# Performance work log

Measured on AMD Instinct MI355X. Metric: run time of the kernel, lower is better.

Reference implementation:

```python
"""Hybrid streaming-encoder residual block (DEPTH layers) with two parallel linear-attention mixers.

Per layer:
  h = RMSNorm(x)
  one combined input projection of h -> Gated DeltaNet q/k/v/z/beta/a | GLA q/k/v/r/low-rank gate | two branch gates
  branch A: Gated DeltaNet (short causal conv + SiLU on q/k/v, L2-normed q/k, per-head decay, chunked delta rule)
  branch B: GLA (low-rank data-dependent per-key-channel decay, chunked)
  m = sigmoid(gA) * (oA @ P_A) + sigmoid(gB) * (oB @ P_B);  x = x + m @ W_out
  x = x + ConvGLU(RMSNorm(x))  (gate path passes a width-3 causal depthwise conv before SiLU)
Final RMSNorm.

Inputs: x (BATCH, SEQ, D_MODEL) float32 plus per-layer parameters stacked on a leading DEPTH axis.
Output: (BATCH, SEQ, D_MODEL).
"""
import math
import jax, jax.numpy as jnp
from jax import lax
import numpy as np

D_MODEL = 4096
BATCH = 4
SEQ = 2048
DEPTH = 1

CHUNK = 64
DN_HEADS = 16
DN_DK = 128
DN_DV = 128
DN_CONV = 4
DN_KEY = DN_HEADS * DN_DK
DN_VAL = DN_HEADS * DN_DV
DN_QKV = 2 * DN_KEY + DN_VAL
GLA_HEADS = 8
GLA_DK = 128
GLA_DV = 256
GLA_KEY = GLA_HEADS * GLA_DK
GLA_VAL = GLA_HEADS * GLA_DV
GLA_RANK = 16
GLA_TAU = 16
GLA_BLOCK = 16
D_FF = 11008
FFN_CONV = 3
EPS = 1e-6
IN_SIZES = (DN_QKV, DN_VAL, DN_HEADS, DN_HEADS, GLA_KEY, GLA_KEY, GLA_VAL, GLA_VAL, GLA_RANK, D_MODEL, D_MODEL)
IN_COLS = DN_QKV + DN_VAL + 2 * DN_HEADS + 2 * GLA_KEY + 2 * GLA_VAL + GLA_RANK + 2 * D_MODEL


def rms_norm(x, w):
    xf = x.astype(jnp.float32)
    y = xf * lax.rsqrt(jnp.mean(xf * xf, axis=-1, keepdims=True) + EPS)
    return (y * w.astype(jnp.float32)).astype(x.dtype)


def gated_rms_norm(o, w, z):
    of = o.astype(jnp.float32)
    y = of * lax.rsqrt(jnp.mean(of * of, axis=-1, keepdims=True) + EPS)
    return y * w.astype(jnp.float32) * jax.nn.silu(z.astype(jnp.float32))


def l2_norm(x):
    return x * lax.rsqrt(jnp.sum(x * x, axis=-1, keepdims=True) + EPS)


def causal_dwconv(x, w):
    K = w.shape[0]
    T = x.shape[1]
    xp = jnp.pad(x, ((0, 0), (K - 1, 0), (0, 0)))
    y = xp[:, 0:T, :] * w[0]
    for i in range(1, K):
        y = y + xp[:, i:i + T, :] * w[i]
    return y


def gated_deltanet_chunked(q, k, v, beta, g):
    Bsz, T, H, dk = q.shape
    dv = v.shape[-1]
    N = T // CHUNK

    def chunks(t):
        return t.reshape(Bsz, N, CHUNK, H, t.shape[-1]).transpose(1, 0, 3, 2, 4)

    q = chunks(q) * (DN_DK ** -0.5)
    k = chunks(k)
    v = chunks(v)
    beta = chunks(beta[..., None])[..., 0]
    g = chunks(g[..., None])[..., 0]
    b = jnp.cumsum(g, axis=-1)
    tril = jnp.tril(jnp.ones((CHUNK, CHUNK), bool))
    decay = jnp.exp(jnp.where(tril, b[..., :, None] - b[..., None, :], -jnp.inf))
    k_beta = k * beta[..., None]
    a = jnp.einsum('nbhid,nbhjd->nbhij', k_beta, k) * decay
    eye = jnp.broadcast_to(jnp.eye(CHUNK, dtype=jnp.float32), a.shape)
    t_inv = lax.linalg.triangular_solve(a, eye, left_side=True, lower=True, unit_diagonal=True)
    w = t_inv @ (k_beta * jnp.exp(b)[..., None])
    u = t_inv @ (v * beta[..., None])
    att = jnp.einsum('nbhid,nbhjd->nbhij', q, k) * decay

    def step(S, c):
        qc, kc, uc, wc, attc, bc = c
        v_new = uc - wc @ S
        o = (qc * jnp.exp(bc)[..., None]) @ S + attc @ v_new
        b_last = bc[..., -1:]
        S = jnp.exp(b_last)[..., None] * S + jnp.einsum('bhcd,bhce->bhde', kc * jnp.exp(b_last - bc)[..., None], v_new)
        return S, o

    S0 = jnp.zeros((Bsz, H, dk, dv), jnp.float32)
    _, o = lax.scan(step, S0, (q, k, u, w, att, b))
    return o.transpose(1, 0, 3, 2, 4).reshape(Bsz, T, H, dv)


def gla_chunked(q, k, v, gk):
    Bsz, T, H, dk = q.shape
    dv = v.shape[-1]
    N = T // GLA_BLOCK

    def blocks(t):
        return t.reshape(Bsz, N, GLA_BLOCK, H, t.shape[-1]).transpose(1, 0, 3, 2, 4)

    causal = jnp.tril(jnp.ones((GLA_BLOCK, GLA_BLOCK), bool))[:, :, None]

    def step(S, blk):
        qb, kb, vb, gb = blk
        b = jnp.cumsum(gb, axis=2)
        diff = jnp.where(causal, b[:, :, :, None, :] - b[:, :, None, :, :], -jnp.inf)
        att = jnp.sum(qb[:, :, :, None, :] * kb[:, :, None, :, :] * jnp.exp(diff), axis=-1)
        o = jnp.einsum('bhid,bhde->bhie', qb * jnp.exp(b), S) + jnp.einsum('bhij,bhje->bhie', att, vb)
        b_last = b[:, :, -1:, :]
        S = jnp.exp(b_last[:, :, 0, :, None]) * S + jnp.einsum('bhjd,bhje->bhde', kb * jnp.exp(b_last - b), vb)
        return S, o

    S0 = jnp.zeros((Bsz, H, dk, dv), jnp.float32)
    _, o = lax.scan(step, S0, (blocks(q * (GLA_DK ** -0.5)), blocks(k), blocks(v), blocks(gk)))
    return o.transpose(1, 0, 3, 2, 4).reshape(Bsz, T, H, dv)


def mixer_sublayer(x, norm_w, w_in, dn_conv_w, dn_a_log, dn_dt_bias, dn_norm_w,
                   gla_w_alpha2, gla_b_alpha, gla_norm_w, w_branch_dn, w_branch_gla, w_out):
    Bsz, T, _ = x.shape
    f32 = jnp.float32
    h = rms_norm(x, norm_w)
    proj = h @ w_in
    split_at = list(np.cumsum(IN_SIZES)[:-1])
    (dn_qkv, dn_z, dn_b, dn_a, gl_q, gl_k, gl_v, gl_r, gl_lr, gate_dn, gate_gla) = jnp.split(proj, split_at, axis=-1)

    qkv = jax.nn.silu(causal_dwconv(dn_qkv, dn_conv_w)).astype(f32)
    dq, dk, dv = jnp.split(qkv, [DN_KEY, 2 * DN_KEY], axis=-1)
    dq = l2_norm(dq.reshape(Bsz, T, DN_HEADS, DN_DK))
    dk = l2_norm(dk.reshape(Bsz, T, DN_HEADS, DN_DK))
    dv = dv.reshape(Bsz, T, DN_HEADS, DN_DV)
    beta = jax.nn.sigmoid(dn_b.astype(f32))
    g = -jnp.exp(dn_a_log.astype(f32)) * jax.nn.softplus(dn_a.astype(f32) + dn_dt_bias.astype(f32))
    o_dn = gated_deltanet_chunked(dq, dk, dv, beta, g)
    o_dn = gated_rms_norm(o_dn, dn_norm_w, dn_z.reshape(Bsz, T, DN_HEADS, DN_DV))
    o_dn = o_dn.reshape(Bsz, T, DN_VAL).astype(x.dtype)

    gq = gl_q.astype(f32).reshape(Bsz, T, GLA_HEADS, GLA_DK)
    gk_ = gl_k.astype(f32).reshape(Bsz, T, GLA_HEADS, GLA_DK)
    gv = gl_v.astype(f32).reshape(Bsz, T, GLA_HEADS, GLA_DV)
    log_alpha = jax.nn.log_sigmoid((gl_lr @ gla_w_alpha2 + gla_b_alpha).astype(f32)) / GLA_TAU
    log_alpha = log_alpha.reshape(Bsz, T, GLA_HEADS, GLA_DK)
    o_gla = gla_chunked(gq, gk_, gv, log_alpha)
    o_gla = gated_rms_norm(o_gla, gla_norm_w, gl_r.reshape(Bsz, T, GLA_HEADS, GLA_DV))
    o_gla = o_gla.reshape(Bsz, T, GLA_VAL).astype(x.dtype)

    merged = jax.nn.sigmoid(gate_dn) * (o_dn @ w_branch_dn) + jax.nn.sigmoid(gate_gla) * (o_gla @ w_branch_gla)
    return x + merged @ w_out


def ffn_sublayer(x, norm_w, w_ffn_in, ffn_conv_w, ffn_conv_b, w_ffn_out):
    h = rms_norm(x, norm_w)
    gate, up = jnp.split(h @ w_ffn_in, 2, axis=-1)
    gate = causal_dwconv(gate, ffn_conv_w) + ffn_conv_b
    return x + (jax.nn.silu(gate) * up) @ w_ffn_out


def setup_inputs(seed: int = 0) -> dict:
    key = jax.random.key(seed)
    ks = jax.random.split(key, 20)
    f32 = jnp.float32
    L = DEPTH

    def nrm(k, shape, scale):
        return jax.random.normal(k, shape, f32) * scale

    x = jax.random.normal(ks[0], (BATCH, SEQ, D_MODEL), f32)
    norm_mix_w = 1.0 + nrm(ks[1], (L, D_MODEL), 0.01)
    w_in = nrm(ks[2], (L, D_MODEL, IN_COLS), D_MODEL ** -0.5)
    dn_conv_w = nrm(ks[3], (L, DN_CONV, DN_QKV), DN_CONV ** -0.5)
    dn_a_log = jnp.log(jax.random.uniform(ks[4], (L, DN_HEADS), f32, 1.0, 16.0))
    dt = jnp.exp(jax.random.uniform(ks[5], (L, DN_HEADS), f32, math.log(1e-3), math.log(1e-1)))
    dn_dt_bias = dt + jnp.log(-jnp.expm1(-dt))
    dn_norm_w = 1.0 + nrm(ks[6], (L, DN_DV), 0.01)
    gla_w_alpha2 = nrm(ks[7], (L, GLA_RANK, GLA_KEY), GLA_RANK ** -0.5)
    gla_b_alpha = nrm(ks[8], (L, GLA_KEY), 0.01)
    gla_norm_w = 1.0 + nrm(ks[9], (L, GLA_DV), 0.01)
    w_branch_dn = nrm(ks[10], (L, DN_VAL, D_MODEL), DN_VAL ** -0.5)
    w_branch_gla = nrm(ks[11], (L, GLA_VAL, D_MODEL), GLA_VAL ** -0.5)
    w_out = nrm(ks[12], (L, D_MODEL, D_MODEL), D_MODEL ** -0.5)
    norm_ffn_w = 1.0 + nrm(ks[13], (L, D_MODEL), 0.01)
    w_ffn_in = nrm(ks[14], (L, D_MODEL, 2 * D_FF), D_MODEL ** -0.5)
    ffn_conv_w = nrm(ks[15], (L, FFN_CONV, D_FF), FFN_CONV ** -0.5)
    ffn_conv_b = nrm(ks[16], (L, D_FF), 0.01)
    w_ffn_out = nrm(ks[17], (L, D_FF, D_MODEL), D_FF ** -0.5)
    norm_final_w = 1.0 + nrm(ks[18], (D_MODEL,), 0.01)
    return {'x': x, 'norm_mix_w': norm_mix_w, 'w_in': w_in, 'dn_conv_w': dn_conv_w,
            'dn_a_log': dn_a_log, 'dn_dt_bias': dn_dt_bias, 'dn_norm_w': dn_norm_w,
            'gla_w_alpha2': gla_w_alpha2, 'gla_b_alpha': gla_b_alpha, 'gla_norm_w': gla_norm_w,
            'w_branch_dn': w_branch_dn, 'w_branch_gla': w_branch_gla, 'w_out': w_out,
            'norm_ffn_w': norm_ffn_w, 'w_ffn_in': w_ffn_in, 'ffn_conv_w': ffn_conv_w,
            'ffn_conv_b': ffn_conv_b, 'w_ffn_out': w_ffn_out, 'norm_final_w': norm_final_w}


def reference(x, norm_mix_w, w_in, dn_conv_w, dn_a_log, dn_dt_bias, dn_norm_w,
              gla_w_alpha2, gla_b_alpha, gla_norm_w, w_branch_dn, w_branch_gla, w_out,
              norm_ffn_w, w_ffn_in, ffn_conv_w, ffn_conv_b, w_ffn_out, norm_final_w):
    for l in range(DEPTH):
        x = mixer_sublayer(x, norm_mix_w[l], w_in[l], dn_conv_w[l], dn_a_log[l], dn_dt_bias[l], dn_norm_w[l],
                           gla_w_alpha2[l], gla_b_alpha[l], gla_norm_w[l], w_branch_dn[l], w_branch_gla[l], w_out[l])
        x = ffn_sublayer(x, norm_ffn_w[l], w_ffn_in[l], ffn_conv_w[l], ffn_conv_b[l], w_ffn_out[l])
    return rms_norm(x, norm_final_w)
```

## Files before the change

### kernel.hip

```cpp
#define MK_ONE_LAUNCH 1
#include <hip/hip_runtime.h>
#include <cstdio>
#include <cstdint>
namespace pg8 {
#define PG8_LAS __attribute__((address_space(3)))
typedef unsigned short bf16_t;
typedef short bf16x8 __attribute__((ext_vector_type(8)));
typedef float f32x4 __attribute__((ext_vector_type(4)));
typedef unsigned u32x4 __attribute__((ext_vector_type(4)));
constexpr int BM = 256, BK = 64, HALF = 128, HTB = HALF * BK * 2  , STAGE_BYTES = 8 * HTB, NXCD = 8, WGM = 8;

__host__ __device__ __forceinline__ int lds_byte(int r, int c) { const int st = (r >> 4) * 2 + (c >> 5), rr = r & 15, cc = c & 31, ob = rr * 64 + cc * 2; return st * 1024 + (ob ^ (((ob >> 9) & 1) << 5)); }
__host__ __device__ __forceinline__ void stage_rc(int b, int& R, int& C) { const int st = b / 1024, sb = b % 1024, swz = sb ^ (((sb >> 9) & 1) << 5); R = (st >> 1) * 16 + swz / 64; C = (st & 1) * 32 + (swz % 64) / 2; }
__host__ __device__ __forceinline__ int perm32(int rho) { const int n = rho >> 4, i = rho & 15; return 8 * (i >> 2) + 4 * n + (i & 3); }

struct Unit { int pm, pn; };
struct Gemm { const bf16_t* A; const bf16_t* Bt; int M, N, K; };

struct StaticOrder {
    int nM, nN, nwg, G, c;
    __host__ __device__ void init(int M, int N, int G_, int c_) { nM = M / BM; nN = N / BM; nwg = nM * nN; G = G_; c = c_; }
    __host__ __device__ bool next(int i, Unit& u) const {
        const long L = (long)i * G + c; if (L >= nwg) return false;
        int wgid = (int)L; { const int q = nwg / NXCD, r = nwg % NXCD, xcd = wgid % NXCD, off = wgid / NXCD; wgid = (xcd < r ? xcd * (q + 1) : r * (q + 1) + (xcd - r) * q) + off; }
        const int nig = WGM * nN, gid = wgid / nig, fm = gid * WGM, gsz = (nM - fm) < WGM ? (nM - fm) : WGM;
        u.pm = fm + ((wgid % nig) % gsz); u.pn = (wgid % nig) / gsz; return true;
    }
    __device__ __forceinline__ void a_ready(const Unit&) const {}
    __device__ __forceinline__ void done(const Unit&) const {}
};

__device__ __forceinline__ unsigned cvt_pk_bf16(float lo, float hi) { unsigned r; asm volatile("v_cvt_pk_bf16_f32 %0, %1, %2" : "=v"(r) : "v"(lo), "v"(hi)); return r; }
__device__ __forceinline__ float bf_lo(unsigned w) { return __uint_as_float(w << 16); }
__device__ __forceinline__ float bf_hi(unsigned w) { return __uint_as_float(w & 0xffff0000u); }
__device__ __forceinline__ float sigm(float x) { return __builtin_amdgcn_rcpf(1.0f + __expf(-x)); }
template <int N> __device__ __forceinline__ float dpp_shr(float old, float x) { return __int_as_float(__builtin_amdgcn_update_dpp(__float_as_int(old), __float_as_int(x), 0x110 + N, 0xf, 0xf, false)); }
template <int N> __device__ __forceinline__ float dpp_shl(float x) { return __int_as_float(__builtin_amdgcn_update_dpp(0, __float_as_int(x), 0x100 + N, 0xf, 0xf, true)); }
#define PG8_DPP_SHR(old, x, n) dpp_shr<n>((old), (x))
#define PG8_DPP_SHL(x, n) dpp_shl<n>((x))
enum { EPI_BF16 = 0, EPI_BRA = 1, EPI_BRB = 2, EPI_RES = 3 };
template <int MODE> struct Epi {
    static constexpr bool PERM = true, AFTER_DRAIN = false;
    bf16_t* Ob; int ldo; float* Of; int ldf; const float* R; int ldr; const bf16_t* Gt; int ldg;
    __device__ __forceinline__ void operator()(const f32x4 (&acc)[2][2][4][2], const Unit& u, int wr, int wc, int fr, int fq) const {
        const int row0 = u.pm * BM + wr * 64 + fr, col0 = u.pn * BM + wc * 32 + 8 * fq;
#pragma unroll
        for (int ai = 0; ai < 2; ++ai)
#pragma unroll
            for (int m = 0; m < 4; ++m) { const size_t row = (size_t)(row0 + ai * HALF + m * 16);
#pragma unroll
                for (int bj = 0; bj < 2; ++bj) { const int col = col0 + bj * HALF; f32x4 v0 = acc[ai][bj][m][0], v1 = acc[ai][bj][m][1];
                    if (MODE == EPI_BRA || MODE == EPI_BRB) { const u32x4 g = *(const u32x4*)(Gt + row * ldg + col);
                        v0[0] *= sigm(bf_lo(g.x)); v0[1] *= sigm(bf_hi(g.x)); v0[2] *= sigm(bf_lo(g.y)); v0[3] *= sigm(bf_hi(g.y));
                        v1[0] *= sigm(bf_lo(g.z)); v1[1] *= sigm(bf_hi(g.z)); v1[2] *= sigm(bf_lo(g.w)); v1[3] *= sigm(bf_hi(g.w)); }
                    if (MODE == EPI_BRB) { const float* t = Of + row * ldf + col; v0 += *(const f32x4*)t; v1 += *(const f32x4*)(t + 4); }
                    if (MODE == EPI_RES) { const float* t = R + row * ldr + col; v0 += *(const f32x4*)t; v1 += *(const f32x4*)(t + 4); }
                    if (MODE == EPI_BF16 || MODE == EPI_BRB) { u32x4 w; w.x = cvt_pk_bf16(v0[0], v0[1]); w.y = cvt_pk_bf16(v0[2], v0[3]); w.z = cvt_pk_bf16(v1[0], v1[1]); w.w = cvt_pk_bf16(v1[2], v1[3]);
                        *(u32x4*)(Ob + row * ldo + col) = w; }
                    else { float* o = Of + row * ldf + col; *(f32x4*)o = v0; *(f32x4*)(o + 4) = v1; } }
                asm volatile("" ::: "memory"); }
    }
};

struct EpiGlu {
    static constexpr bool PERM = true, AFTER_DRAIN = false;
    bf16_t* HID; int ldh; const float* cw; const float* cb; int nch; float* GTAIL; float* GHEAD; float* UHEAD; PG8_LAS float* xl;
    __device__ __forceinline__ void operator()(const f32x4 (&acc)[2][2][4][2], const Unit& u, int wr, int wc, int fr, int fq) const {
        const int ch0 = u.pn * 128 + wc * 32 + 8 * fq;
        if (fr >= 14) {
#pragma unroll
            for (int ai = 0; ai < 2; ++ai) { PG8_LAS float* d = xl + ((wr * 4 + wc) * 2 + ai) * 64 + (fr - 14) * 32 + 8 * fq; *(PG8_LAS f32x4*)d = acc[ai][0][3][0]; *(PG8_LAS f32x4*)(d + 4) = acc[ai][0][3][1]; }
        }
        asm volatile("s_waitcnt lgkmcnt(0)" ::: "memory"); __builtin_amdgcn_s_barrier(); asm volatile("" ::: "memory");
        f32x4 w[3][2], bb[2];
#pragma unroll
        for (int k = 0; k < 3; ++k) { w[k][0] = *(const f32x4*)(cw + (size_t)k * nch + ch0); w[k][1] = *(const f32x4*)(cw + (size_t)k * nch + ch0 + 4); }
        bb[0] = *(const f32x4*)(cb + ch0); bb[1] = *(const f32x4*)(cb + ch0 + 4);
#pragma unroll
        for (int ai = 0; ai < 2; ++ai) {
            f32x4 p1[2], p2[2];
            { f32x4 t0 = (f32x4){0.f, 0.f, 0.f, 0.f}, t1 = t0;
              if (!(ai == 0 && wr == 0)) { const int pwr = wr ^ 1, pai = (wr == 1) ? ai : ai - 1; const PG8_LAS float* sp = xl + ((pwr * 4 + wc) * 2 + pai) * 64 + (fr & 1) * 32 + 8 * fq; t0 = *(const PG8_LAS f32x4*)sp; t1 = *(const PG8_LAS f32x4*)(sp + 4); }
#pragma unroll
              for (int j = 0; j < 4; ++j) { p1[0][j] = PG8_DPP_SHL(t0[j], 15); p1[1][j] = PG8_DPP_SHL(t1[j], 15); p2[0][j] = PG8_DPP_SHL(t0[j], 14); p2[1][j] = PG8_DPP_SHL(t1[j], 14); } }
#pragma unroll
            for (int m = 0; m < 4; ++m) {
                const size_t row = (size_t)(u.pm * BM + ai * HALF + wr * 64 + m * 16 + fr);
                f32x4 hv[2];
#pragma unroll
                for (int n = 0; n < 2; ++n)
#pragma unroll
                    for (int j = 0; j < 4; ++j) { const float g = acc[ai][0][m][n][j];
                        const float g1 = PG8_DPP_SHR(p1[n][j], g, 1), g2 = PG8_DPP_SHR(p2[n][j], g, 2);
                        p1[n][j] = PG8_DPP_SHL(g, 15); p2[n][j] = PG8_DPP_SHL(g, 14);
                        const float y = bb[n][j] + w[0][n][j] * g2 + w[1][n][j] * g1 + w[2][n][j] * g;
                        hv[n][j] = y * __builtin_amdgcn_rcpf(1.0f + __expf(-y)) * acc[ai][1][m][n][j]; }
                u32x4 o; o.x = cvt_pk_bf16(hv[0][0], hv[0][1]); o.y = cvt_pk_bf16(hv[0][2], hv[0][3]); o.z = cvt_pk_bf16(hv[1][0], hv[1][1]); o.w = cvt_pk_bf16(hv[1][2], hv[1][3]);
                *(u32x4*)(HID + row * ldh + ch0) = o;
            }
        }
        if (wr == 0 && fr < 2) { float* g = GHEAD + ((size_t)u.pm * 2 + fr) * nch + ch0; float* q = UHEAD + ((size_t)u.pm * 2 + fr) * nch + ch0;
            *(f32x4*)g = acc[0][0][0][0]; *(f32x4*)(g + 4) = acc[0][0][0][1]; *(f32x4*)q = acc[0][1][0][0]; *(f32x4*)(q + 4) = acc[0][1][0][1]; }
        if (wr == 1 && fr >= 14) { float* g = GTAIL + ((size_t)u.pm * 2 + (fr - 14)) * nch + ch0; *(f32x4*)g = acc[1][0][3][0]; *(f32x4*)(g + 4) = acc[1][0][3][1]; }
    }
};

template <class Epi, class Sched, bool ALIGN_EPI = false, bool SP2 = false>
__device__ __forceinline__ void gemm_phase(PG8_LAS unsigned char* lds, const Gemm g, const Sched& S, const Epi& E) {
    const int tid = threadIdx.x, wid = __builtin_amdgcn_readfirstlane(tid >> 6), lane = tid & 63, wr = wid >> 2, wc = wid & 3, fr = lane & 15, fq = lane >> 4;
    const int K = g.K, nt = K / BK;
    unsigned voffA[2], voffB[2];
#pragma unroll
    for (int i = 0; i < 2; ++i) { int R, C; stage_rc(tid * 16 + i * 8192, R, C); const int Rb = Epi::PERM ? ((R & ~31) + perm32(R & 31)) : R;
        voffA[i] = (unsigned)(R * K + C) * 2u; voffB[i] = (unsigned)(Rb * K + C) * 2u; }
    const size_t kstep = (size_t)(BK * 2);
    const size_t hstep = (size_t)HALF * K * 2;
    const size_t tstep = 2 * hstep;
    const unsigned ldsw = (unsigned)wid * 1024u;
    const int aoff = lds_byte(wr * 64 + fr, fq * 8), boff = lds_byte(wc * 32 + fr, fq * 8);
#define PG8_SA(b, h) (((b) * 2 + (h)) * HTB)
#define PG8_SB(b, h) ((4 + (b) * 2 + (h)) * HTB)
#define PG8_STAGE(bufoff, gbase, voff) do { _Pragma("unroll") for (int _i = 0; _i < 2; ++_i) \
        __builtin_amdgcn_global_load_lds((const unsigned*)((const char*)(gbase) + (voff)[_i]), (PG8_LAS unsigned*)(lds + (bufoff) + ldsw + _i * 8192), 16, 0, 0); } while (0)
#define PG8_LDA(dst, b, h) do { _Pragma("unroll") for (int m = 0; m < 4; ++m) _Pragma("unroll") for (int k = 0; k < 2; ++k) dst[m][k] = *(const PG8_LAS bf16x8*)(lds + PG8_SA(b, h) + aoff + m * 2048 + k * 1024); } while (0)
#define PG8_LDB(dst, b, h) do { _Pragma("unroll") for (int n = 0; n < 2; ++n) _Pragma("unroll") for (int k = 0; k < 2; ++k) dst[n][k] = *(const PG8_LAS bf16x8*)(lds + PG8_SB(b, h) + boff + n * 2048 + k * 1024); } while (0)
#define PG8_MMA(ai, bj, At, Bt) do { __builtin_amdgcn_s_setprio(1); _Pragma("unroll") for (int m = 0; m < 4; ++m) _Pragma("unroll") for (int n = 0; n < 2; ++n) _Pragma("unroll") for (int k = 0; k < 2; ++k) \
        acc[ai][bj][m][n] = __builtin_amdgcn_mfma_f32_16x16x32_bf16(Bt[n][k], At[m][k], acc[ai][bj][m][n], 0, 0, 0); __builtin_amdgcn_s_setprio(0); } while (0)
#define PG8_WAIT_V(n) asm volatile("s_waitcnt vmcnt(" #n ")" ::: "memory")
#define PG8_WAIT_L(n) asm volatile("s_waitcnt lgkmcnt(" #n ")" ::: "memory")
#define PG8_BAR __builtin_amdgcn_s_barrier()
#define PG8_SCHED __builtin_amdgcn_sched_barrier(0)
    Unit cur, nxt; int ui = 0;
    if (!S.next(0, cur)) return;
    f32x4 acc[2][2][4][2];
#pragma unroll
    for (int a = 0; a < 2; ++a)
#pragma unroll
        for (int b = 0; b < 2; ++b)
#pragma unroll
            for (int m = 0; m < 4; ++m)
#pragma unroll
                for (int n = 0; n < 2; ++n) acc[a][b][m][n] = (f32x4){0.f, 0.f, 0.f, 0.f};
    bf16x8 At[4][2], B0[2][2], B1[2][2];
    const char* cA = (const char*)g.A + (size_t)cur.pm * tstep; const char* cB = (const char*)g.Bt + (size_t)cur.pn * tstep;
    S.a_ready(cur);
    if constexpr (SP2) {
        PG8_STAGE(PG8_SB(0, 0), cB, voffB); PG8_STAGE(PG8_SB(0, 1), cB + hstep, voffB); PG8_STAGE(PG8_SA(0, 0), cA, voffA); PG8_STAGE(PG8_SA(0, 1), cA + hstep, voffA);
        if (wr == 1) PG8_BAR;
        PG8_WAIT_V(2); PG8_BAR;
        PG8_STAGE(PG8_SB(1, 0), cB + kstep, voffB); PG8_STAGE(PG8_SA(1, 0), cA + kstep, voffA); PG8_STAGE(PG8_SB(1, 1), cB + hstep + kstep, voffB);
        PG8_WAIT_V(6); PG8_BAR;
    } else {
        PG8_STAGE(PG8_SB(0, 0), cB, voffB); PG8_STAGE(PG8_SA(0, 0), cA, voffA); PG8_STAGE(PG8_SB(0, 1), cB + hstep, voffB); PG8_STAGE(PG8_SA(0, 1), cA + hstep, voffA);
        if (wr == 1) PG8_BAR;
        PG8_WAIT_V(4); PG8_BAR;
        PG8_STAGE(PG8_SB(1, 0), cB + kstep, voffB); PG8_STAGE(PG8_SA(1, 0), cA + kstep, voffA); PG8_STAGE(PG8_SB(1, 1), cB + hstep + kstep, voffB);
        PG8_WAIT_V(6); PG8_BAR;
    }
    for (;;) {
        const bool has_next = S.next(ui + 1, nxt);
        const char* nA = has_next ? (const char*)g.A + (size_t)nxt.pm * tstep : cA; const char* nB = has_next ? (const char*)g.Bt + (size_t)nxt.pn * tstep : cB;
        for (int t = 0; t < nt; t += 2) {
            const bool last = (t == nt - 2);
            const char* a1 = cA + (size_t)(t + 1) * kstep;
            const char* a2 = last ? nA : cA + (size_t)(t + 2) * kstep; const char* b2 = last ? nB : cB + (size_t)(t + 2) * kstep;
            const char* a3 = a2 + kstep; const char* b3 = b2 + kstep;
            if (last && has_next) S.a_ready(nxt);
            if constexpr (SP2) {
            PG8_LDB(B0, 0, 0); PG8_LDB(B1, 0, 1); PG8_SCHED; PG8_LDA(At, 0, 0); PG8_STAGE(PG8_SA(1, 1), a1 + hstep, voffA);
            PG8_WAIT_V(8); PG8_WAIT_L(0); PG8_BAR; PG8_MMA(0, 0, At, B0); PG8_MMA(0, 1, At, B1); PG8_BAR; PG8_SCHED;
            PG8_LDA(At, 0, 1); PG8_STAGE(PG8_SB(0, 0), b2, voffB); PG8_STAGE(PG8_SB(0, 1), b2 + hstep, voffB); PG8_STAGE(PG8_SA(0, 0), a2, voffA);
            PG8_WAIT_V(8); PG8_WAIT_L(0); PG8_BAR; PG8_MMA(1, 0, At, B0); PG8_MMA(1, 1, At, B1); PG8_BAR; PG8_SCHED;
            PG8_LDB(B0, 1, 0); PG8_LDB(B1, 1, 1); PG8_SCHED; PG8_LDA(At, 1, 0); PG8_STAGE(PG8_SA(0, 1), a2 + hstep, voffA);
            PG8_WAIT_V(8); PG8_WAIT_L(0); PG8_BAR; PG8_MMA(0, 0, At, B0); PG8_MMA(0, 1, At, B1); PG8_BAR; PG8_SCHED;
            PG8_LDA(At, 1, 1); PG8_STAGE(PG8_SB(1, 0), b3, voffB); PG8_STAGE(PG8_SB(1, 1), b3 + hstep, voffB); PG8_STAGE(PG8_SA(1, 0), a3, voffA);
            PG8_WAIT_V(8); PG8_WAIT_L(0); PG8_BAR; PG8_MMA(1, 0, At, B0); PG8_MMA(1, 1, At, B1); PG8_BAR; PG8_SCHED;
            } else {
            PG8_LDB(B0, 0, 0); PG8_SCHED; PG8_LDA(At, 0, 0); PG8_STAGE(PG8_SA(1, 1), a1 + hstep, voffA);
            PG8_WAIT_L(8); PG8_BAR; PG8_WAIT_L(0); PG8_MMA(0, 0, At, B0); PG8_BAR; PG8_SCHED;
            PG8_LDB(B1, 0, 1); PG8_STAGE(PG8_SB(0, 0), b2, voffB);
            PG8_BAR; PG8_WAIT_L(0); PG8_MMA(0, 1, At, B1); PG8_BAR;
            PG8_LDA(At, 0, 1); PG8_STAGE(PG8_SA(0, 0), a2, voffA);
            PG8_BAR; PG8_WAIT_L(0); PG8_MMA(1, 0, At, B0); PG8_BAR; PG8_SCHED;
            PG8_STAGE(PG8_SB(0, 1), b2 + hstep, voffB);
            PG8_WAIT_V(6); PG8_BAR; PG8_MMA(1, 1, At, B1); PG8_BAR;
            PG8_LDB(B0, 1, 0); PG8_SCHED; PG8_LDA(At, 1, 0); PG8_STAGE(PG8_SA(0, 1), a2 + hstep, voffA);
            PG8_WAIT_L(8); PG8_BAR; PG8_WAIT_L(0); PG8_MMA(0, 0, At, B0); PG8_BAR; PG8_SCHED;
            PG8_LDB(B1, 1, 1); PG8_STAGE(PG8_SB(1, 0), b3, voffB);
            PG8_BAR; PG8_WAIT_L(0); PG8_MMA(0, 1, At, B1); PG8_BAR;
            PG8_LDA(At, 1, 1); PG8_STAGE(PG8_SA(1, 0), a3, voffA);
            PG8_BAR; PG8_WAIT_L(0); PG8_MMA(1, 0, At, B0); PG8_BAR; PG8_SCHED;
            PG8_STAGE(PG8_SB(1, 1), b3 + hstep, voffB);
            PG8_WAIT_V(6); PG8_BAR; PG8_MMA(1, 1, At, B1); PG8_BAR;
            }
        }
        if constexpr (ALIGN_EPI) { if (wr == 0) PG8_BAR; }
        if constexpr (!Epi::AFTER_DRAIN) { E(acc, cur, wr, wc, fr, fq); S.done(cur); }
        if (!has_next) break;
#pragma unroll
        for (int a = 0; a < 2; ++a)
#pragma unroll
            for (int b = 0; b < 2; ++b)
#pragma unroll
                for (int m = 0; m < 4; ++m)
#pragma unroll
                    for (int n = 0; n < 2; ++n) acc[a][b][m][n] = (f32x4){0.f, 0.f, 0.f, 0.f};
        cur = nxt; cA = nA; cB = nB; ++ui;
        if constexpr (ALIGN_EPI) { if (wr == 1) PG8_BAR; }
    }
    PG8_WAIT_V(0);
    if constexpr (!ALIGN_EPI) { if (wr == 0) PG8_BAR; }
    PG8_BAR;
    if constexpr (Epi::AFTER_DRAIN) { E.fused(acc, cur, wr, wc, fr, fq, lds, wid, lane); S.done(cur); }
#undef PG8_SA
#undef PG8_SB
#undef PG8_STAGE
#undef PG8_LDA
#undef PG8_LDB
#undef PG8_MMA
#undef PG8_WAIT_V
#undef PG8_WAIT_L
#undef PG8_BAR
#undef PG8_SCHED
}
}

constexpr int NWAVES = 8;
constexpr int BATCH = 4, SEQ = 2048, D = 4096, M = BATCH * SEQ;
constexpr int DN_H = 16, DN_DK = 128, DN_DV = 128, DN_KEY = 2048, DN_VAL = 2048, DN_QKV = 6144;
constexpr int GL_H = 8, GL_DK = 128, GL_DV = 256, GL_KEY = 1024, GL_VAL = 2048, GL_RANK = 16;
constexpr int DFF = 11008, IN_COLS = 22576;
constexpr float EPS = 1e-6f;
constexpr int PN = 22528;
constexpr int PC_QKV = 0, PC_Z = 6144, PC_GQ = 8192, PC_GK = 9216, PC_GV = 10240, PC_GR = 12288, PC_GATE_DN = 14336, PC_GATE_GLA = 18432;
constexpr int PSM = 64;
constexpr int NGU = 2 * DFF;

constexpr size_t MiB = 1u << 20;
constexpr size_t WS_CTL = 0, CTL_ZERO_BYTES = 1 * MiB;
constexpr size_t WS_WIN = 1 * MiB, WS_WSM = 177 * MiB, WS_WBDN = 178 * MiB, WS_WBGLA = 194 * MiB, WS_WOUT = 210 * MiB, WS_WFIN = 242 * MiB, WS_WFOUT = 414 * MiB;
constexpr size_t WS_H = 500 * MiB, WS_PROJ = 564 * MiB, WS_PSMALL = 916 * MiB;
constexpr size_t WS_DW = 918 * MiB, WS_DQE = 950 * MiB, WS_DKT = 982 * MiB, WS_DAT = 1014 * MiB, WS_DU = 1030 * MiB, WS_DDL = 1094 * MiB;
constexpr size_t WS_GQE = 1096 * MiB, WS_GKT = 1112 * MiB, WS_GAT = 1128 * MiB, WS_GVT = 1136 * MiB, WS_GDL = 1168 * MiB;
constexpr size_t WS_EK = 1170 * MiB;
constexpr size_t WS_QF = 918 * MiB, WS_KF = 982 * MiB, WS_VF = 1046 * MiB, WS_BETA = 1094 * MiB, WS_G = WS_BETA + 512 * 1024;
constexpr size_t WS_ODN = 1208 * MiB, WS_OGLA = 1272 * MiB, WS_ONDN = 1336 * MiB, WS_ONGLA = 1368 * MiB, WS_END = 1400 * MiB;
constexpr size_t WS_TMP = 918 * MiB, WS_MERGED = 1046 * MiB, WS_X1 = 1110 * MiB, WS_GU = WS_PROJ, WS_HID = WS_WIN;
static_assert(WS_WIN + (size_t)PN * D * 2 <= WS_WSM && WS_WFIN + (size_t)NGU * D * 2 <= WS_WFOUT && WS_WFOUT + (size_t)D * DFF * 2 <= WS_H, "ws map (weights)");
static_assert(WS_PROJ + (size_t)M * PN * 2 <= WS_PSMALL && WS_GU + (size_t)M * NGU * 2 <= WS_PSMALL && WS_HID + (size_t)M * DFF * 2 <= WS_WSM, "ws map (activations)");
static_assert(WS_X1 + (size_t)M * D * 4 <= WS_ONDN, "ws map (x1)");
constexpr size_t WS_GTAIL = WS_MERGED, WS_GHEAD = WS_MERGED + 4 * MiB, WS_UHEAD = WS_MERGED + 8 * MiB;
constexpr int CW_BAR = 4096;

constexpr int RING_OFF = 0, RING_BYTES = 131072;
constexpr int LDSCTL_OFF = RING_BYTES, MISC_OFF = LDSCTL_OFF + 320;
constexpr int XL_OFF = LDSCTL_OFF + 1024;
constexpr int LDS_BYTES = 147456;

#define GAS __attribute__((address_space(1)))
#define LAS __attribute__((address_space(3)))
typedef unsigned short bf16;
typedef unsigned v4u __attribute__((ext_vector_type(4)));
typedef unsigned v2u __attribute__((ext_vector_type(2)));
typedef float f32x4 __attribute__((ext_vector_type(4)));
typedef float f32x2 __attribute__((ext_vector_type(2)));
typedef short bf16x8 __attribute__((ext_vector_type(8)));
typedef GAS unsigned gu32;
#define RLX_AGENT __ATOMIC_RELAXED, __HIP_MEMORY_SCOPE_AGENT
#define LDS_WAIT() asm volatile("s_waitcnt lgkmcnt(0)" ::: "memory")
#define VM_WAIT() asm volatile("s_waitcnt vmcnt(0)" ::: "memory")
__device__ __forceinline__ unsigned f2bf(float f) { unsigned u = __builtin_bit_cast(unsigned, f); return (u + 0x7fffu + ((u >> 16) & 1u)) >> 16; }
__device__ __forceinline__ unsigned pk2(float lo, float hi) { return f2bf(lo) | (f2bf(hi) << 16); }
__device__ __forceinline__ float bflo(unsigned w) { return __uint_as_float(w << 16); }
__device__ __forceinline__ float bfhi(unsigned w) { return __uint_as_float(w & 0xffff0000u); }
__device__ __forceinline__ float bf1(bf16 b) { return __uint_as_float((unsigned)b << 16); }
__device__ __forceinline__ float sigmoid_f(float x) { return 1.0f / (1.0f + expf(-x)); }
__device__ __forceinline__ float silu_f(float x) { return x / (1.0f + expf(-x)); }
__device__ __forceinline__ float softplus_f(float x) { return fmaxf(x, 0.f) + log1pf(expf(-fabsf(x))); }
__device__ __forceinline__ float logsigmoid_f(float x) { return fminf(x, 0.f) - log1pf(expf(-fabsf(x))); }
__device__ __forceinline__ float wave_sum(float v) {
#pragma unroll
    for (int o = 1; o < 64; o <<= 1) v += __shfl_xor(v, o);
    return v;
}

#define XB_TMO      128
#define XB_XCNT(j)  (256  + 64 * (j))
#define XB_XSUB(j)  (1280 + 64 * (j))
#define XB_XGEN(j)  (2304 + 64 * (j))
#define XB_TOP      3328
#define XB_TOPGEN   3392
#define XCD_BAR_WORDS 3456
#define XB_SPIN_CAP (1u << 18)

__device__ __forceinline__ unsigned xb_ld(unsigned* p)              { return __hip_atomic_load(p, __ATOMIC_RELAXED, __HIP_MEMORY_SCOPE_AGENT); }
__device__ __forceinline__ unsigned xb_add(unsigned* p, unsigned v) { return __hip_atomic_fetch_add(p, v, __ATOMIC_RELAXED, __HIP_MEMORY_SCOPE_AGENT); }
__device__ __forceinline__ unsigned xb_xcc_id() { return (unsigned)__builtin_amdgcn_s_getreg((3 << 11) | 20) & 0xFu; }
#define XB_SPIN(cond, bar) do { unsigned _sp = 0; while (cond) { __builtin_amdgcn_s_sleep(1); \
    if ((++_sp & 255u) == 0u) { if (xb_ld(&(bar)[XB_TMO])) break; if (_sp > XB_SPIN_CAP) { atomicAdd(&(bar)[XB_TMO], 1u); break; } } } } while (0)

struct XcdBarrier {
    unsigned* bar; unsigned x;
    volatile LAS unsigned* st;
};

__device__ __forceinline__ XcdBarrier xcd_barrier_post(unsigned* bar, volatile LAS unsigned* st) {
    XcdBarrier b; b.bar = bar; b.x = xb_xcc_id(); b.st = st;
    if (threadIdx.x == 0) (void)xb_add(&bar[XB_XCNT(b.x)], 1u);
    return b;
}
__device__ __forceinline__ void xcd_barrier_complete(unsigned* bar, unsigned x, unsigned& nloc, unsigned& nx) {
    const unsigned G = gridDim.x * gridDim.y * gridDim.z;
    unsigned sum, cnt, mine, sp = 0u;
    for (;;) {
        sum = 0u; cnt = 0u; mine = 0u;
#pragma unroll
        for (unsigned j = 0; j < 16; ++j) { const unsigned c = xb_ld(&bar[XB_XCNT(j)]); sum += c; cnt += (c > 0u) ? 1u : 0u; mine = (j == x) ? c : mine; }
        if (sum == G) break;
        __builtin_amdgcn_s_sleep(1);
        if ((++sp & 255u) == 0u) { if (xb_ld(&bar[XB_TMO])) break; if (sp > XB_SPIN_CAP) { atomicAdd(&bar[XB_TMO], 1u); break; } }
    }
    nloc = mine > 0u ? mine : 1u; nx = cnt > 0u ? cnt : 1u;
}

__device__ __forceinline__ void xcd_barrier(const XcdBarrier& b) {
    asm volatile("s_waitcnt vmcnt(0)" ::: "memory");
    __syncthreads();
    if (threadIdx.x == 0) {
        unsigned* bar = b.bar;
        __builtin_amdgcn_s_waitcnt(0);
        unsigned nloc = b.st[0], nx = b.st[1];
        if (nloc == 0u) { xcd_barrier_complete(bar, b.x, nloc, nx); b.st[0] = nloc; b.st[1] = nx; }
        const unsigned old = xb_add(&bar[XB_XSUB(b.x)], 1u);
        const unsigned gen = old / nloc;
        if (old + 1u == (gen + 1u) * nloc) {
            __builtin_amdgcn_fence(__ATOMIC_RELEASE, "agent");
            asm volatile("s_waitcnt vmcnt(0)" ::: "memory");
            const unsigned og = xb_add(&bar[XB_TOP], 1u);
            const unsigned tg = og / nx;
            if (og + 1u == (tg + 1u) * nx) xb_add(&bar[XB_TOPGEN], 1u);
            else XB_SPIN(xb_ld(&bar[XB_TOPGEN]) == tg, bar);
            __builtin_amdgcn_fence(__ATOMIC_ACQUIRE, "agent");
            xb_add(&bar[XB_XGEN(b.x)], 1u);
            asm volatile("s_waitcnt vmcnt(0)" ::: "memory");
        } else {
            XB_SPIN(xb_ld(&bar[XB_XGEN(b.x)]) == gen, bar);
            __builtin_amdgcn_fence(__ATOMIC_ACQUIRE, "agent");
            asm volatile("s_waitcnt vmcnt(0)" ::: "memory");
        }
    }
    __syncthreads();
}

struct Frame {
    LAS unsigned char* lds;
    volatile LAS unsigned* MISC;
    gu32* ctl;
    int tid, lane, wave;
    int vcu, G;
    unsigned char* ws;
    const float* in[19];
    float* out;
};
enum { I_X = 0, I_NORM_MIX, I_W_IN, I_DN_CONV, I_DN_ALOG, I_DN_DTB, I_DN_NORM, I_GL_WA2, I_GL_BA, I_GL_NORM, I_W_BDN, I_W_BGLA, I_W_OUT, I_NORM_FFN, I_W_FIN, I_FFN_CW, I_FFN_CB, I_W_FOUT, I_NORM_FIN };

__device__ __forceinline__ void transpose_item(const float* W, size_t ldw, int k0, int sn0, bf16* WT, size_t ldk, int dn0, LAS float* scr, int lane) {
#pragma unroll 8
    for (int i = 0; i < 32; ++i) { const int kk = 2 * i + (lane >> 5); scr[kk * 33 + (lane & 31)] = W[(size_t)(k0 + kk) * ldw + sn0 + (lane & 31)]; }
    LDS_WAIT(); asm volatile("" ::: "memory");
    const int c = lane & 7;
#pragma unroll
    for (int j = 0; j < 4; ++j) { const int n = (lane >> 3) + 8 * j; const LAS float* s = scr + (8 * c) * 33 + n;
        v4u o; o.x = pk2(s[0 * 33], s[1 * 33]); o.y = pk2(s[2 * 33], s[3 * 33]); o.z = pk2(s[4 * 33], s[5 * 33]); o.w = pk2(s[6 * 33], s[7 * 33]);
        *(GAS v4u*)(WT + (size_t)(dn0 + n) * ldk + k0 + 8 * c) = o; }
    LDS_WAIT(); asm volatile("" ::: "memory");
}
__device__ __forceinline__ void rms_row(const float* xrow, const float* w, bf16* obf, float* of32, int lane) {
    const GAS f32x4* xr = (const GAS f32x4*)xrow + lane;
    f32x4 v[16]; float s = 0.f;
#pragma unroll
    for (int j = 0; j < 16; ++j) { v[j] = xr[64 * j]; s += (v[j].x * v[j].x + v[j].y * v[j].y) + (v[j].z * v[j].z + v[j].w * v[j].w); }
    const float rstd = 1.0f / sqrtf(wave_sum(s) * (1.f / D) + EPS);
    const GAS f32x4* wr = (const GAS f32x4*)w + lane;
    if (obf) { GAS v2u* o8 = (GAS v2u*)obf + lane;
#pragma unroll
        for (int j = 0; j < 16; ++j) { const f32x4 g = wr[64 * j]; v2u o; o.x = pk2(v[j].x * rstd * g.x, v[j].y * rstd * g.y); o.y = pk2(v[j].z * rstd * g.z, v[j].w * rstd * g.w); o8[64 * j] = o; } }
    else { GAS f32x4* o = (GAS f32x4*)of32 + lane;
#pragma unroll
        for (int j = 0; j < 16; ++j) { const f32x4 g = wr[64 * j]; o[64 * j] = (f32x4){v[j].x * rstd * g.x, v[j].y * rstd * g.y, v[j].z * rstd * g.z, v[j].w * rstd * g.w}; } }
}

__device__ __forceinline__ void p0_prologue(Frame& F) {
    LAS float* scr = (LAS float*)(F.lds + RING_OFF + F.wave * 16384);
    const int gw = F.vcu * NWAVES + F.wave, NGW = F.G * NWAVES;
    bf16* WIN = (bf16*)(F.ws + WS_WIN); bf16* WSM = (bf16*)(F.ws + WS_WSM); bf16* WBDN = (bf16*)(F.ws + WS_WBDN); bf16* WBGLA = (bf16*)(F.ws + WS_WBGLA);
    bf16* WOUT = (bf16*)(F.ws + WS_WOUT); bf16* WFIN = (bf16*)(F.ws + WS_WFIN); bf16* WFOUT = (bf16*)(F.ws + WS_WFOUT);
    constexpr int NB_IN = PN / 32, I_IN = (D / 64) * NB_IN;
    constexpr int I_SM = (D / 64) * 2;
    constexpr int I_BR = (2048 / 64) * (D / 32);
    constexpr int I_OUT = (D / 64) * (D / 32);
    constexpr int NB_FI = NGU / 32, I_FI = (D / 64) * NB_FI;
    constexpr int I_FO = (DFF / 64) * (D / 32);
    constexpr int NITEMS = I_IN + I_SM + 2 * I_BR + I_OUT + I_FI + I_FO;
    for (int it = gw; it < NITEMS; it += NGW) {
        int r = it;
        if (r < I_IN) { const int kb = r / NB_IN, nb = r % NB_IN, n0 = 32 * nb; const int sn0 = n0 + (n0 >= PC_GATE_DN ? 48 : (n0 >= PC_GQ ? 32 : 0));
            transpose_item(F.in[I_W_IN], IN_COLS, 64 * kb, sn0, WIN, D, n0, scr, F.lane); continue; } r -= I_IN;
        if (r < I_SM) { const int kb = r >> 1, nb = r & 1; transpose_item(F.in[I_W_IN], IN_COLS, 64 * kb, nb ? 14368 : 8192, WSM, D, 32 * nb, scr, F.lane); continue; } r -= I_SM;
        if (r < I_BR) { const int kb = r / (D / 32), nb = r % (D / 32); transpose_item(F.in[I_W_BDN], D, 64 * kb, 32 * nb, WBDN, 2048, 32 * nb, scr, F.lane); continue; } r -= I_BR;
        if (r < I_BR) { const int kb = r / (D / 32), nb = r % (D / 32); transpose_item(F.in[I_W_BGLA], D, 64 * kb, 32 * nb, WBGLA, 2048, 32 * nb, scr, F.lane); continue; } r -= I_BR;
        if (r < I_OUT) { const int kb = r / (D / 32), nb = r % (D / 32); transpose_item(F.in[I_W_OUT], D, 64 * kb, 32 * nb, WOUT, D, 32 * nb, scr, F.lane); continue; } r -= I_OUT;
        if (r < I_FI) { const int kb = r / NB_FI, nb = r % NB_FI, n0 = 32 * nb, j = n0 >> 8, i = n0 & 255; const int sn0 = (i < 128) ? (128 * j + i) : (DFF + 128 * j + (i - 128));
            transpose_item(F.in[I_W_FIN], NGU, 64 * kb, sn0, WFIN, D, n0, scr, F.lane); continue; } r -= I_FI;
        { const int kb = r / (D / 32), nb = r % (D / 32); transpose_item(F.in[I_W_FOUT], D, 64 * kb, 32 * nb, WFOUT, DFF, 32 * nb, scr, F.lane); }
    }
    bf16* H = (bf16*)(F.ws + WS_H);
    for (int m = gw; m < M; m += NGW) rms_row(F.in[I_X] + (size_t)m * D, F.in[I_NORM_MIX], H + (size_t)m * D, nullptr, F.lane);
}

__device__ __forceinline__ void p1_skinny(Frame& F) {
    const bf16* H = (const bf16*)(F.ws + WS_H); const bf16* WSM = (const bf16*)(F.ws + WS_WSM); float* PS = (float*)(F.ws + WS_PSMALL);
    const int lane = F.lane, fr = lane & 15, fq = lane >> 4;
    for (int t = (int)blockIdx.x + F.G * F.wave; t < M / 16; t += F.G * NWAVES) {
        const int row0 = 16 * t;
        const bf16* ap = H + (size_t)(row0 + fr) * D + 8 * fq; const bf16* bp = WSM + (size_t)fr * D + 8 * fq;
        f32x4 acc[4] = {{0.f, 0.f, 0.f, 0.f}, {0.f, 0.f, 0.f, 0.f}, {0.f, 0.f, 0.f, 0.f}, {0.f, 0.f, 0.f, 0.f}};
#pragma unroll 4
        for (int kk = 0; kk < D / 32; ++kk) {
            const bf16x8 a = *(const GAS bf16x8*)(ap + kk * 32);
#pragma unroll
            for (int cb = 0; cb < 4; ++cb) { const bf16x8 b = *(const GAS bf16x8*)(bp + (size_t)cb * 16 * D + kk * 32); acc[cb] = __builtin_amdgcn_mfma_f32_16x16x32_bf16(a, b, acc[cb], 0, 0, 0); }
        }
#pragma unroll
        for (int cb = 0; cb < 4; ++cb)
#pragma unroll
            for (int r = 0; r < 4; ++r) PS[(size_t)(row0 + 4 * fq + r) * PSM + cb * 16 + fr] = acc[cb][r];
    }
}


constexpr int PQ = 136, PT = 72;
constexpr float QSCALE = 0.08838834764831845f;
__device__ __forceinline__ float silu_fast(float x) { return x / (1.0f + __expf(-x)); }
__device__ __forceinline__ v4u pack8(const float* y) { v4u o; o.x = pk2(y[0], y[1]); o.y = pk2(y[2], y[3]); o.z = pk2(y[4], y[5]); o.w = pk2(y[6], y[7]); return o; }
#define MFMA16(a, b, c) __builtin_amdgcn_mfma_f32_16x16x32_bf16((a), (b), (c), 0, 0, 0)

__device__ __forceinline__ void dn_conv16(const bf16* P, const float* cw, int tg, int t, int col, float (&y)[16]) {
#pragma unroll
    for (int c = 0; c < 16; ++c) y[c] = 0.f;
#pragma unroll
    for (int i = 0; i < 4; ++i) {
        const bool ok = (t - 3 + i >= 0); const float m = ok ? 1.f : 0.f;
        const bf16* src = P + (size_t)(ok ? tg - 3 + i : tg) * PN + PC_QKV + col;
        const v4u x0 = *(const GAS v4u*)src, x1 = *(const GAS v4u*)(src + 8);
        const float* w = cw + (size_t)i * DN_QKV + col;
        const f32x4 w0 = *(const GAS f32x4*)w * m, w1 = *(const GAS f32x4*)(w + 4) * m, w2 = *(const GAS f32x4*)(w + 8) * m, w3 = *(const GAS f32x4*)(w + 12) * m;
        y[0] += w0.x * bflo(x0.x); y[1] += w0.y * bfhi(x0.x); y[2] += w0.z * bflo(x0.y); y[3] += w0.w * bfhi(x0.y);
        y[4] += w1.x * bflo(x0.z); y[5] += w1.y * bfhi(x0.z); y[6] += w1.z * bflo(x0.w); y[7] += w1.w * bfhi(x0.w);
        y[8] += w2.x * bflo(x1.x); y[9] += w2.y * bfhi(x1.x); y[10] += w2.z * bflo(x1.y); y[11] += w2.w * bfhi(x1.y);
        y[12] += w3.x * bflo(x1.z); y[13] += w3.y * bfhi(x1.z); y[14] += w3.z * bflo(x1.w); y[15] += w3.w * bfhi(x1.w);
    }
#pragma unroll
    for (int c = 0; c < 16; ++c) y[c] = silu_fast(y[c]);
}

constexpr int LP_KN = 0, LP_QN = 17408, LP_KB = 34816, LP_KDT = 52224, LP_RHS = 0, LP_A = 70656, LP_BV = 87040, LP_BETA = 87296;
__device__ __forceinline__ void dn_prep_chunk(Frame& F, int ch) {
    const int tid = F.tid, lane = F.lane, wave = F.wave, fr = lane & 15, fq = lane >> 4;
    const int h = ch & 15, bn = ch >> 4, n = bn & 31, b = bn >> 5, tg0 = b * SEQ + n * 64;
    const size_t id = (size_t)((b * DN_H + h) * 32 + n);
    LAS unsigned char* L = F.lds + RING_OFF;
    LAS bf16* Kn = (LAS bf16*)(L + LP_KN); LAS bf16* Qn = (LAS bf16*)(L + LP_QN); LAS bf16* KB = (LAS bf16*)(L + LP_KB); LAS bf16* KDTl = (LAS bf16*)(L + LP_KDT);
    LAS float* RHS = (LAS float*)(L + LP_RHS); LAS float* Al = (LAS float*)(L + LP_A); LAS float* bv = (LAS float*)(L + LP_BV); LAS float* betav = (LAS float*)(L + LP_BETA);
    const bf16* PROJ = (const bf16*)(F.ws + WS_PROJ); const float* PS = (const float*)(F.ws + WS_PSMALL);
    bf16* DW = (bf16*)(F.ws + WS_DW) + id * 8192; bf16* DQE = (bf16*)(F.ws + WS_DQE) + id * 8192; bf16* DKT = (bf16*)(F.ws + WS_DKT) + id * 8192;
    bf16* DAT = (bf16*)(F.ws + WS_DAT) + id * 4096; float* DU = (float*)(F.ws + WS_DU) + id * 8192; float* DDL = (float*)(F.ws + WS_DDL);
    if (tid < 64) {
        const int tg = tg0 + tid;
        float g = -expf(F.in[I_DN_ALOG][h]) * softplus_f(PS[(size_t)tg * PSM + 16 + h] + F.in[I_DN_DTB][h]);
#pragma unroll
        for (int o = 1; o < 64; o <<= 1) { const float tt = __shfl_up(g, o); if (lane >= o) g += tt; }
        bv[tid] = g; betav[tid] = sigmoid_f(PS[(size_t)tg * PSM + h]);
    }
    const int row = tid >> 3, cg = tid & 7, t = n * 64 + row, tg = tg0 + row, c0 = 16 * cg;
    float q[16], k[16], v[16];
    dn_conv16(PROJ, F.in[I_DN_CONV], tg, t, h * 128 + c0, q); asm volatile("" ::: "memory");
    dn_conv16(PROJ, F.in[I_DN_CONV], tg, t, 2048 + h * 128 + c0, k); asm volatile("" ::: "memory");
    dn_conv16(PROJ, F.in[I_DN_CONV], tg, t, 4096 + h * 128 + c0, v);
    float sq = 0.f, sk = 0.f;
#pragma unroll
    for (int c = 0; c < 16; ++c) { sq += q[c] * q[c]; sk += k[c] * k[c]; }
    sq += __shfl_xor(sq, 1); sq += __shfl_xor(sq, 2); sq += __shfl_xor(sq, 4);
    sk += __shfl_xor(sk, 1); sk += __shfl_xor(sk, 2); sk += __shfl_xor(sk, 4);
    const float iq = QSCALE / sqrtf(sq + EPS), ik = 1.0f / sqrtf(sk + EPS);
#pragma unroll
    for (int c = 0; c < 16; ++c) { q[c] *= iq; k[c] *= ik; }
    __syncthreads();
    const float bt = bv[row], bl = bv[63], beta = betav[row], eb = __expf(bt), ekd = __expf(bl - bt);
    {
        float tmp[16];
        *(LAS v4u*)(Kn + row * PQ + c0) = pack8(k); *(LAS v4u*)(Kn + row * PQ + c0 + 8) = pack8(k + 8);
        *(LAS v4u*)(Qn + row * PQ + c0) = pack8(q); *(LAS v4u*)(Qn + row * PQ + c0 + 8) = pack8(q + 8);
#pragma unroll
        for (int c = 0; c < 16; ++c) tmp[c] = k[c] * beta;
        *(LAS v4u*)(KB + row * PQ + c0) = pack8(tmp); *(LAS v4u*)(KB + row * PQ + c0 + 8) = pack8(tmp + 8);
#pragma unroll
        for (int c = 0; c < 16; ++c) KDTl[(c0 + c) * PT + row] = (bf16)f2bf(k[c] * ekd);
#pragma unroll
        for (int c = 0; c < 16; ++c) tmp[c] = q[c] * eb;
        *(GAS v4u*)(DQE + row * 128 + c0) = pack8(tmp); *(GAS v4u*)(DQE + row * 128 + c0 + 8) = pack8(tmp + 8);
        if (tid == 0) DDL[id] = expf(bl);
    }
    __syncthreads();
    {
        const int rb = wave >> 1;
        f32x4 kk[2] = {{0.f, 0.f, 0.f, 0.f}, {0.f, 0.f, 0.f, 0.f}}, qk[2] = {{0.f, 0.f, 0.f, 0.f}, {0.f, 0.f, 0.f, 0.f}};
#pragma unroll
        for (int ks = 0; ks < 4; ++ks) {
            const bf16x8 a = *(const LAS bf16x8*)(Kn + (16 * rb + fr) * PQ + 32 * ks + 8 * fq);
#pragma unroll
            for (int c2 = 0; c2 < 2; ++c2) { const int cb = (wave & 1) * 2 + c2;
                const bf16x8 b1 = *(const LAS bf16x8*)(KB + (16 * cb + fr) * PQ + 32 * ks + 8 * fq);
                const bf16x8 b2 = *(const LAS bf16x8*)(Qn + (16 * cb + fr) * PQ + 32 * ks + 8 * fq);
                kk[c2] = MFMA16(a, b1, kk[c2]); qk[c2] = MFMA16(a, b2, qk[c2]); }
        }
#pragma unroll
        for (int c2 = 0; c2 < 2; ++c2) { const int cb = (wave & 1) * 2 + c2, i = 16 * cb + fr, j0 = 16 * rb + 4 * fq; const float bi = bv[i];
            f32x4 av; float at[4];
#pragma unroll
            for (int r = 0; r < 4; ++r) { const int j = j0 + r; const float dec = (i >= j) ? __expf(bi - bv[j]) : 0.f; av[r] = (i > j) ? kk[c2][r] * dec : 0.f; at[r] = (i >= j) ? qk[c2][r] * dec : 0.f; }
            *(LAS f32x4*)(Al + i * 64 + j0) = av;
            v2u w; w.x = pk2(at[0], at[1]); w.y = pk2(at[2], at[3]); *(GAS v2u*)(DAT + i * 64 + j0) = w; }
#pragma unroll
        for (int i = 0; i < 2; ++i) { const int id2 = tid + 512 * i, r = id2 >> 3, c = id2 & 7; *(GAS v4u*)(DKT + r * 64 + 8 * c) = *(const LAS v4u*)(KDTl + r * PT + 8 * c); }
    }
    __syncthreads();
    {
#pragma unroll
        for (int c = 0; c < 16; c += 4) {
            *(LAS f32x4*)(RHS + row * 256 + c0 + c) = (f32x4){k[c] * beta * eb, k[c + 1] * beta * eb, k[c + 2] * beta * eb, k[c + 3] * beta * eb};
            *(LAS f32x4*)(RHS + row * 256 + 128 + c0 + c) = (f32x4){v[c] * beta, v[c + 1] * beta, v[c + 2] * beta, v[c + 3] * beta}; }
    }
    __syncthreads();
    if (wave < 4) {
        const int c = 64 * wave + lane;
        float X[64];
#pragma unroll
        for (int i = 0; i < 64; ++i) {
            float x0 = RHS[i * 256 + c], x1 = 0.f, x2 = 0.f, x3 = 0.f;
#pragma unroll
            for (int j4 = 0; j4 < i; j4 += 4) {
                const f32x4 a = *(const LAS f32x4*)(Al + i * 64 + j4);
                x0 -= a.x * X[j4];
                if (j4 + 1 < i) x1 -= a.y * X[j4 + 1];
                if (j4 + 2 < i) x2 -= a.z * X[j4 + 2];
                if (j4 + 3 < i) x3 -= a.w * X[j4 + 3];
            }
            X[i] = (x0 + x1) + (x2 + x3);
            asm volatile("" ::: "memory");
        }
        if (wave < 2) {
#pragma unroll
            for (int i = 0; i < 64; ++i) DW[i * 128 + c] = (bf16)f2bf(-X[i]);
        } else {
#pragma unroll
            for (int i = 0; i < 64; ++i) DU[i * 128 + (c - 128)] = X[i];
        }
    }
    __syncthreads();
}

constexpr int LG_QE = 0, LG_KE = 17408, LG_VT = 34816, LG_LR = 71680, LG_TOT = 75776;
__device__ __forceinline__ void gla_prep_chunk(Frame& F, int ch) {
    const int tid = F.tid, lane = F.lane, wave = F.wave, fr = lane & 15, fq = lane >> 4;
    const int h = ch & 7, bn = ch >> 3, n = bn & 31, b = bn >> 5, tg0 = b * SEQ + n * 64;
    const size_t id = (size_t)((b * GL_H + h) * 32 + n);
    LAS unsigned char* L = F.lds + RING_OFF;
    LAS bf16* QEl = (LAS bf16*)(L + LG_QE); LAS bf16* KEl = (LAS bf16*)(L + LG_KE); LAS bf16* VTl = (LAS bf16*)(L + LG_VT);
    LAS float* lrl = (LAS float*)(L + LG_LR); LAS float* tot = (LAS float*)(L + LG_TOT);
    const bf16* PROJ = (const bf16*)(F.ws + WS_PROJ); const float* PS = (const float*)(F.ws + WS_PSMALL);
    bf16* GQE = (bf16*)(F.ws + WS_GQE) + id * 8192; bf16* GKT = (bf16*)(F.ws + WS_GKT) + id * 8192; bf16* GAT = (bf16*)(F.ws + WS_GAT) + id * 4096;
    bf16* GVT = (bf16*)(F.ws + WS_GVT) + id * 16384; float* GDL = (float*)(F.ws + WS_GDL) + id * 128;
#pragma unroll
    for (int i = 0; i < 2; ++i) { const int e = tid + 512 * i; lrl[e] = PS[(size_t)(tg0 + (e >> 4)) * PSM + 32 + (e & 15)]; }
#pragma unroll
    for (int i = 0; i < 4; ++i) { const int e = tid + 512 * i, r = e >> 5, c = e & 31; const v4u x = *(const GAS v4u*)(PROJ + (size_t)(tg0 + r) * PN + PC_GV + h * 256 + 8 * c);
        LAS bf16* d = VTl + (8 * c) * PT + r;
        d[0 * PT] = (bf16)(x.x & 0xffffu); d[1 * PT] = (bf16)(x.x >> 16); d[2 * PT] = (bf16)(x.y & 0xffffu); d[3 * PT] = (bf16)(x.y >> 16);
        d[4 * PT] = (bf16)(x.z & 0xffffu); d[5 * PT] = (bf16)(x.z >> 16); d[6 * PT] = (bf16)(x.w & 0xffffu); d[7 * PT] = (bf16)(x.w >> 16); }
    const int d = tid & 127, rg = tid >> 7, r0 = 16 * rg, col = h * 128 + d;
    float w2[16];
#pragma unroll
    for (int r = 0; r < 16; ++r) w2[r] = F.in[I_GL_WA2][(size_t)r * GL_KEY + col];
    const float ba = F.in[I_GL_BA][col];
    float qv[16], kv[16];
#pragma unroll
    for (int i = 0; i < 16; ++i) { const size_t o = (size_t)(tg0 + r0 + i) * PN + h * 128 + d; qv[i] = bf1(PROJ[o + PC_GQ]) * QSCALE; kv[i] = bf1(PROJ[o + PC_GK]); }
    __syncthreads();
    float cs[16]; float run = 0.f;
#pragma unroll
    for (int i = 0; i < 16; ++i) { float x = ba;
#pragma unroll
        for (int r = 0; r < 16; r += 4) { const f32x4 l4 = *(const LAS f32x4*)(lrl + (r0 + i) * 16 + r); x += l4.x * w2[r] + l4.y * w2[r + 1] + l4.z * w2[r + 2] + l4.w * w2[r + 3]; }
        run += (fminf(x, 0.f) - __logf(1.0f + __expf(-fabsf(x)))) * (1.f / 16.f); cs[i] = run; }
    tot[rg * 128 + d] = run;
    __syncthreads();
    float off = 0.f, bl = 0.f;
#pragma unroll
    for (int g = 0; g < 4; ++g) { const float tg_ = tot[g * 128 + d]; if (g < rg) off += tg_; bl += tg_; }
    {
        float kd[16];
#pragma unroll
        for (int i = 0; i < 16; ++i) { const float bb = off + cs[i]; QEl[(r0 + i) * PQ + d] = (bf16)f2bf(qv[i] * __expf(bb)); KEl[(r0 + i) * PQ + d] = (bf16)f2bf(kv[i] * __expf(-bb)); kd[i] = kv[i] * __expf(bl - bb); }
        *(GAS v4u*)(GKT + d * 64 + r0) = pack8(kd); *(GAS v4u*)(GKT + d * 64 + r0 + 8) = pack8(kd + 8);
        if (rg == 0) GDL[d] = expf(bl);
    }
    __syncthreads();
    {
        const int rb = wave >> 1;
        f32x4 qk[2] = {{0.f, 0.f, 0.f, 0.f}, {0.f, 0.f, 0.f, 0.f}};
#pragma unroll
        for (int ks = 0; ks < 4; ++ks) {
            const bf16x8 a = *(const LAS bf16x8*)(KEl + (16 * rb + fr) * PQ + 32 * ks + 8 * fq);
#pragma unroll
            for (int c2 = 0; c2 < 2; ++c2) { const int cb = (wave & 1) * 2 + c2; const bf16x8 b2 = *(const LAS bf16x8*)(QEl + (16 * cb + fr) * PQ + 32 * ks + 8 * fq); qk[c2] = MFMA16(a, b2, qk[c2]); }
        }
#pragma unroll
        for (int c2 = 0; c2 < 2; ++c2) { const int cb = (wave & 1) * 2 + c2, i = 16 * cb + fr, j0 = 16 * rb + 4 * fq; float at[4];
#pragma unroll
            for (int r = 0; r < 4; ++r) at[r] = (i >= j0 + r) ? qk[c2][r] : 0.f;
            v2u w; w.x = pk2(at[0], at[1]); w.y = pk2(at[2], at[3]); *(GAS v2u*)(GAT + i * 64 + j0) = w; }
#pragma unroll
        for (int i = 0; i < 2; ++i) { const int e = tid + 512 * i, r = e >> 4, c = e & 15; *(GAS v4u*)(GQE + r * 128 + 8 * c) = *(const LAS v4u*)(QEl + r * PQ + 8 * c); }
#pragma unroll
        for (int i = 0; i < 4; ++i) { const int e = tid + 512 * i, r = e >> 3, c = e & 7; *(GAS v4u*)(GVT + r * 64 + 8 * c) = *(const LAS v4u*)(VTl + r * PT + 8 * c); }
    }
    __syncthreads();
}

constexpr int LS_W = 0, LS_QE = 17408, LS_KDT = 34816, LS_ATT = 53248, LS_VN = 62464, LS_ST0 = 71680, LS_ST1 = 89088, LS_END = 106496;
template <bool DN> __device__ __forceinline__ void scan_task(Frame& F, int bh, int part) {
    constexpr int H = DN ? DN_H : GL_H, DV = DN ? DN_DV : GL_DV;
    const int tid = F.tid, lane = F.lane, wave = F.wave, fr = lane & 15, fq = lane >> 4;
    const int b = bh / H, h = bh % H, dv0 = 64 * part;
    LAS unsigned char* L = F.lds + RING_OFF;
    LAS bf16* Wl = (LAS bf16*)(L + LS_W); LAS bf16* QEl = (LAS bf16*)(L + LS_QE); LAS bf16* KDTl = (LAS bf16*)(L + LS_KDT); LAS bf16* ATTl = (LAS bf16*)(L + LS_ATT);
    LAS bf16* VNt = (LAS bf16*)(L + LS_VN);
    const bf16* gW = (const bf16*)(F.ws + WS_DW) + (size_t)bh * 32 * 8192;
    const bf16* gQE = (const bf16*)(F.ws + (DN ? WS_DQE : WS_GQE)) + (size_t)bh * 32 * 8192;
    const bf16* gKT = (const bf16*)(F.ws + (DN ? WS_DKT : WS_GKT)) + (size_t)bh * 32 * 8192;
    const bf16* gAT = (const bf16*)(F.ws + (DN ? WS_DAT : WS_GAT)) + (size_t)bh * 32 * 4096;
    const float* gU = (const float*)(F.ws + WS_DU) + (size_t)bh * 32 * 8192;
    const bf16* gVT = (const bf16*)(F.ws + WS_GVT) + (size_t)bh * 32 * 16384 + (size_t)dv0 * 64;
    const float* gDL = DN ? (const float*)(F.ws + WS_DDL) + (size_t)bh * 32 : (const float*)(F.ws + WS_GDL) + (size_t)bh * 32 * 128;
    float* gO = (float*)(F.ws + (DN ? WS_ODN : WS_OGLA)) + (size_t)(b * SEQ) * 2048 + h * DV + dv0;
    for (int e = tid; e < 17408 / 4; e += NWAVES * 64) ((LAS unsigned*)(L + LS_ST0))[e] = 0u;
    f32x4 Sacc[4] = {{0.f, 0.f, 0.f, 0.f}, {0.f, 0.f, 0.f, 0.f}, {0.f, 0.f, 0.f, 0.f}, {0.f, 0.f, 0.f, 0.f}};
    const int rw0 = tid >> 4, cw0 = tid & 15;
    const int rk0 = tid >> 3, ck0 = tid & 7;
    const int rb = wave >> 1, cbw = (wave & 1) * 2;
    v4u sW[2], sQ[2], sK[2], sA, sV; f32x4 sDL; float sdl = 0.f; float uN[2][4];
    sW[0] = sW[1] = sQ[0] = sQ[1] = sK[0] = sK[1] = sA = sV = (v4u){0u, 0u, 0u, 0u}; sDL = (f32x4){0.f, 0.f, 0.f, 0.f};
#define SCAN_LOAD(n_) do { const size_t o8 = (size_t)(n_) * 8192, o4 = (size_t)(n_) * 4096; \
        if (DN) { sW[0] = *(const GAS v4u*)(gW + o8 + tid * 8); sW[1] = *(const GAS v4u*)(gW + o8 + 4096 + tid * 8); } \
        sQ[0] = *(const GAS v4u*)(gQE + o8 + tid * 8); sQ[1] = *(const GAS v4u*)(gQE + o8 + 4096 + tid * 8); \
        sK[0] = *(const GAS v4u*)(gKT + o8 + tid * 8); sK[1] = *(const GAS v4u*)(gKT + o8 + 4096 + tid * 8); \
        sA = *(const GAS v4u*)(gAT + o4 + tid * 8); \
        if (DN) { sdl = gDL[(n_)]; _Pragma("unroll") for (int c2 = 0; c2 < 2; ++c2) _Pragma("unroll") for (int r = 0; r < 4; ++r) uN[c2][r] = gU[o8 + (16 * rb + 4 * fq + r) * 128 + dv0 + 16 * (cbw + c2) + fr]; } \
        else { sV = *(const GAS v4u*)(gVT + (size_t)(n_) * 16384 + tid * 8); sDL = *(const GAS f32x4*)(gDL + (n_) * 128 + 16 * wave + 4 * fq); } } while (0)
#define SCAN_STORE() do { \
        if (DN) { *(LAS v4u*)(Wl + rw0 * PQ + 8 * cw0) = sW[0]; *(LAS v4u*)(Wl + (rw0 + 32) * PQ + 8 * cw0) = sW[1]; } \
        *(LAS v4u*)(QEl + rw0 * PQ + 8 * cw0) = sQ[0]; *(LAS v4u*)(QEl + (rw0 + 32) * PQ + 8 * cw0) = sQ[1]; \
        *(LAS v4u*)(KDTl + rk0 * PT + 8 * ck0) = sK[0]; *(LAS v4u*)(KDTl + (rk0 + 64) * PT + 8 * ck0) = sK[1]; \
        *(LAS v4u*)(ATTl + rk0 * PT + 8 * ck0) = sA; \
        if (!DN) *(LAS v4u*)(VNt + rk0 * PT + 8 * ck0) = sV; } while (0)
    SCAN_LOAD(0);
    SCAN_STORE();
    float uC[2][4]; float dlC = sdl; f32x4 dlV = sDL;
#pragma unroll
    for (int c2 = 0; c2 < 2; ++c2)
#pragma unroll
        for (int r = 0; r < 4; ++r) uC[c2][r] = DN ? uN[c2][r] : 0.f;
    __syncthreads();
    for (int n = 0; n < 32; ++n) {
        LAS bf16* Sc = (LAS bf16*)(L + ((n & 1) ? LS_ST1 : LS_ST0)); LAS bf16* Sn = (LAS bf16*)(L + ((n & 1) ? LS_ST0 : LS_ST1));
        if (n + 1 < 32) SCAN_LOAD(n + 1);
        if (DN) {
            f32x4 va[2];
#pragma unroll
            for (int c2 = 0; c2 < 2; ++c2) va[c2] = (f32x4){uC[c2][0], uC[c2][1], uC[c2][2], uC[c2][3]};
#pragma unroll
            for (int ks = 0; ks < 4; ++ks) { const bf16x8 a = *(const LAS bf16x8*)(Wl + (16 * rb + fr) * PQ + 32 * ks + 8 * fq);
#pragma unroll
                for (int c2 = 0; c2 < 2; ++c2) { const bf16x8 bb = *(const LAS bf16x8*)(Sc + (16 * (cbw + c2) + fr) * PQ + 32 * ks + 8 * fq); va[c2] = MFMA16(a, bb, va[c2]); } }
#pragma unroll
            for (int c2 = 0; c2 < 2; ++c2) { v2u w; w.x = pk2(va[c2][0], va[c2][1]); w.y = pk2(va[c2][2], va[c2][3]); *(LAS v2u*)(VNt + (16 * (cbw + c2) + fr) * PT + 16 * rb + 4 * fq) = w; }
            __syncthreads();
        }
        {
            f32x4 oa[2] = {{0.f, 0.f, 0.f, 0.f}, {0.f, 0.f, 0.f, 0.f}};
#pragma unroll
            for (int ks = 0; ks < 4; ++ks) { const bf16x8 a = *(const LAS bf16x8*)(QEl + (16 * rb + fr) * PQ + 32 * ks + 8 * fq);
#pragma unroll
                for (int c2 = 0; c2 < 2; ++c2) { const bf16x8 bb = *(const LAS bf16x8*)(Sc + (16 * (cbw + c2) + fr) * PQ + 32 * ks + 8 * fq); oa[c2] = MFMA16(a, bb, oa[c2]); } }
#pragma unroll
            for (int ks = 0; ks < 2; ++ks) { const bf16x8 a = *(const LAS bf16x8*)(ATTl + (16 * rb + fr) * PT + 32 * ks + 8 * fq);
#pragma unroll
                for (int c2 = 0; c2 < 2; ++c2) { const bf16x8 bb = *(const LAS bf16x8*)(VNt + (16 * (cbw + c2) + fr) * PT + 32 * ks + 8 * fq); oa[c2] = MFMA16(a, bb, oa[c2]); } }
#pragma unroll
            for (int c2 = 0; c2 < 2; ++c2)
#pragma unroll
                for (int r = 0; r < 4; ++r) gO[(size_t)(n * 64 + 16 * rb + 4 * fq + r) * 2048 + 16 * (cbw + c2) + fr] = oa[c2][r];
        }
        {
#pragma unroll
            for (int cb = 0; cb < 4; ++cb) { if (DN) Sacc[cb] *= dlC; else Sacc[cb] *= dlV; }
#pragma unroll
            for (int ks = 0; ks < 2; ++ks) { const bf16x8 a = *(const LAS bf16x8*)(KDTl + (16 * wave + fr) * PT + 32 * ks + 8 * fq);
#pragma unroll
                for (int cb = 0; cb < 4; ++cb) { const bf16x8 bb = *(const LAS bf16x8*)(VNt + (16 * cb + fr) * PT + 32 * ks + 8 * fq); Sacc[cb] = MFMA16(a, bb, Sacc[cb]); } }
#pragma unroll
            for (int cb = 0; cb < 4; ++cb) { v2u w; w.x = pk2(Sacc[cb][0], Sacc[cb][1]); w.y = pk2(Sacc[cb][2], Sacc[cb][3]); *(LAS v2u*)(Sn + (16 * cb + fr) * PQ + 16 * wave + 4 * fq) = w; }
        }
        __syncthreads();
        if (n + 1 < 32) { SCAN_STORE(); dlC = sdl; dlV = sDL;
#pragma unroll
            for (int c2 = 0; c2 < 2; ++c2)
#pragma unroll
                for (int r = 0; r < 4; ++r) uC[c2][r] = DN ? uN[c2][r] : 0.f; }
        __syncthreads();
    }
#undef SCAN_LOAD
#undef SCAN_STORE
}

#ifndef CHUNK_DN
#define CHUNK_DN 1
#endif
#ifndef CHUNK_GLA
#define CHUNK_GLA 1
#endif
__device__ __forceinline__ void p2_prep(Frame& F) {
    const int gw = F.vcu * NWAVES + F.wave, NGW = F.G * NWAVES, lane = F.lane;
    const bf16* PROJ = (const bf16*)(F.ws + WS_PROJ); const float* PS = (const float*)(F.ws + WS_PSMALL);
    float* QF = (float*)(F.ws + WS_QF); float* KF = (float*)(F.ws + WS_KF); float* VF = (float*)(F.ws + WS_VF);
    float* EK = (float*)(F.ws + WS_EK); float* BETA = (float*)(F.ws + WS_BETA); float* GD = (float*)(F.ws + WS_G);
    const float* cw = F.in[I_DN_CONV];
#if !CHUNK_DN
    for (int id = gw; id < M * DN_H; id += NGW) {
        const int tg = id >> 4, h = id & 15, t = tg & (SEQ - 1), d0 = 2 * lane;
        float res[3][2];
#pragma unroll
        for (int p = 0; p < 3; ++p) { const int col = p * 2048 + h * 128 + d0; float y0 = 0.f, y1 = 0.f;
#pragma unroll
            for (int i = 0; i < 4; ++i) { const int tt = t - 3 + i; if (tt >= 0) { const unsigned xw = *(const GAS unsigned*)(PROJ + (size_t)(tg - 3 + i) * PN + PC_QKV + col);
                    const f32x2 w = *(const GAS f32x2*)(cw + (size_t)i * DN_QKV + col); y0 += w.x * bflo(xw); y1 += w.y * bfhi(xw); } }
            res[p][0] = silu_f(y0); res[p][1] = silu_f(y1); }
        const float sq = wave_sum(res[0][0] * res[0][0] + res[0][1] * res[0][1]), sk = wave_sum(res[1][0] * res[1][0] + res[1][1] * res[1][1]);
        const float iq = (1.0f / sqrtf(sq + EPS)) * 0.08838834764831845f, ik = 1.0f / sqrtf(sk + EPS);
        const size_t o = (size_t)tg * DN_KEY + h * 128 + d0;
        *(GAS f32x2*)(QF + o) = (f32x2){res[0][0] * iq, res[0][1] * iq}; *(GAS f32x2*)(KF + o) = (f32x2){res[1][0] * ik, res[1][1] * ik}; *(GAS f32x2*)(VF + o) = (f32x2){res[2][0], res[2][1]};
        if (lane == 0) { BETA[id] = sigmoid_f(PS[(size_t)tg * PSM + h]); GD[id] = -expf(F.in[I_DN_ALOG][h]) * softplus_f(PS[(size_t)tg * PSM + 16 + h] + F.in[I_DN_DTB][h]); }
    }
#else
    for (int ch = F.vcu; ch < BATCH * 32 * DN_H; ch += F.G) dn_prep_chunk(F, ch);
#endif
#if !CHUNK_GLA
    const float* wa2 = F.in[I_GL_WA2]; const float* ba = F.in[I_GL_BA];
    for (int id = gw; id < M * GL_H; id += NGW) {
        const int tg = id >> 3, h = id & 7, c = h * 128 + 2 * lane;
        f32x2 x = *(const GAS f32x2*)(ba + c);
#pragma unroll
        for (int r = 0; r < GL_RANK; ++r) { const float lr = PS[(size_t)tg * PSM + 32 + r]; const f32x2 w = *(const GAS f32x2*)(wa2 + (size_t)r * GL_KEY + c); x.x += lr * w.x; x.y += lr * w.y; }
        *(GAS f32x2*)(EK + (size_t)tg * GL_KEY + c) = (f32x2){expf(logsigmoid_f(x.x) * (1.f / 16.f)), expf(logsigmoid_f(x.y) * (1.f / 16.f))};
    }
#else
    for (int ch = F.vcu; ch < BATCH * 32 * GL_H; ch += F.G) gla_prep_chunk(F, ch);
#endif
}

__device__ __forceinline__ void p3_scan_naive(Frame& F, const int wg) {
    LAS float* sh = (LAS float*)(F.lds + RING_OFF);
    const int tid = F.tid;
    if (wg < 32) {
        const int sub = tid >> 8, tt = tid & 255, e = tt >> 1, half = tt & 1, bh = wg * 2 + sub, b = bh >> 4, h = bh & 15;
        const float* QF = (const float*)(F.ws + WS_QF); const float* KF = (const float*)(F.ws + WS_KF); const float* VF = (const float*)(F.ws + WS_VF);
        const float* BETA = (const float*)(F.ws + WS_BETA); const float* GD = (const float*)(F.ws + WS_G); float* ODN = (float*)(F.ws + WS_ODN);
        float S[64];
#pragma unroll
        for (int d = 0; d < 64; ++d) S[d] = 0.f;
        const float* KQ = (tt < 128) ? KF : QF;
        size_t o = (size_t)(b * SEQ) * DN_KEY + h * 128; int gi = (b * SEQ) * DN_H + h;
        float kqr = KQ[o + (tt & 127)], vr = VF[o + e], be = BETA[gi], gg = GD[gi];
        for (int t = 0; t < SEQ; ++t) {
            LAS float* kq = sh + ((t & 1) * 2 + sub) * 256;
            kq[tt] = kqr; const float v = vr, beta = be, decay = expf(gg); const size_t oc = o;
            if (t + 1 < SEQ) { o += DN_KEY; gi += DN_H; kqr = KQ[o + (tt & 127)]; vr = VF[o + e]; be = BETA[gi]; gg = GD[gi]; }
            __syncthreads();
            const LAS float* kp = kq + 64 * half; const LAS float* qp = kq + 128 + 64 * half;
            float ks0 = 0.f, ks1 = 0.f, ks2 = 0.f, ks3 = 0.f;
#pragma unroll
            for (int d = 0; d < 64; d += 4) { const f32x4 k4 = *(const LAS f32x4*)(kp + d); ks0 += k4.x * S[d]; ks1 += k4.y * S[d + 1]; ks2 += k4.z * S[d + 2]; ks3 += k4.w * S[d + 3]; }
            float ks = (ks0 + ks1) + (ks2 + ks3); ks += __shfl_xor(ks, 1);
            const float delta = beta * (v - decay * ks);
            float o0 = 0.f, o1 = 0.f, o2 = 0.f, o3 = 0.f;
#pragma unroll
            for (int d = 0; d < 64; d += 4) { const f32x4 k4 = *(const LAS f32x4*)(kp + d); const f32x4 q4 = *(const LAS f32x4*)(qp + d);
                S[d] = k4.x * delta + decay * S[d]; S[d + 1] = k4.y * delta + decay * S[d + 1]; S[d + 2] = k4.z * delta + decay * S[d + 2]; S[d + 3] = k4.w * delta + decay * S[d + 3];
                o0 += q4.x * S[d]; o1 += q4.y * S[d + 1]; o2 += q4.z * S[d + 2]; o3 += q4.w * S[d + 3]; }
            float ov = (o0 + o1) + (o2 + o3); ov += __shfl_xor(ov, 1);
            if (half == 0) ODN[oc + e] = ov;
        }
    } else if (wg < 64) {
        const int e = tid >> 1, half = tid & 1, bh = wg - 32, b = bh >> 3, h = bh & 7;
        const bf16* PROJ = (const bf16*)(F.ws + WS_PROJ); const float* EK = (const float*)(F.ws + WS_EK); float* OGLA = (float*)(F.ws + WS_OGLA);
        float S[64];
#pragma unroll
        for (int d = 0; d < 64; ++d) S[d] = 0.f;
        const int ee = tid & 127, role = tid >> 7;
        size_t tg = (size_t)b * SEQ;
        float a0 = (role == 0) ? EK[tg * GL_KEY + h * 128 + ee] : (role == 1) ? bf1(PROJ[tg * PN + PC_GK + h * 128 + ee]) : bf1(PROJ[tg * PN + PC_GQ + h * 128 + ee]) * 0.08838834764831845f;
        float vr = bf1(PROJ[tg * PN + PC_GV + h * 256 + e]);
        for (int t = 0; t < SEQ; ++t) {
            LAS float* buf = sh + (t & 1) * 384;
            if (role < 3) buf[tid] = a0;
            const float v = vr; const size_t tc = tg;
            if (t + 1 < SEQ) { ++tg; a0 = (role == 0) ? EK[tg * GL_KEY + h * 128 + ee] : (role == 1) ? bf1(PROJ[tg * PN + PC_GK + h * 128 + ee]) : bf1(PROJ[tg * PN + PC_GQ + h * 128 + ee]) * 0.08838834764831845f;
                vr = bf1(PROJ[tg * PN + PC_GV + h * 256 + e]); }
            __syncthreads();
            const LAS float* gp = buf + 64 * half;
            float o0 = 0.f, o1 = 0.f, o2 = 0.f, o3 = 0.f;
#pragma unroll
            for (int d = 0; d < 64; d += 4) { const f32x4 g4 = *(const LAS f32x4*)(gp + d); const f32x4 k4 = *(const LAS f32x4*)(gp + 128 + d); const f32x4 q4 = *(const LAS f32x4*)(gp + 256 + d);
                S[d] = g4.x * S[d] + k4.x * v; S[d + 1] = g4.y * S[d + 1] + k4.y * v; S[d + 2] = g4.z * S[d + 2] + k4.z * v; S[d + 3] = g4.w * S[d + 3] + k4.w * v;
                o0 += q4.x * S[d]; o1 += q4.y * S[d + 1]; o2 += q4.z * S[d + 2]; o3 += q4.w * S[d + 3]; }
            float ov = (o0 + o1) + (o2 + o3); ov += __shfl_xor(ov, 1);
            if (half == 0) OGLA[tc * GL_VAL + h * 256 + e] = ov;
        }
    }
}

__device__ __forceinline__ void p4_gated_norm(Frame& F) {
    const int gw = F.vcu * NWAVES + F.wave, NGW = F.G * NWAVES, lane = F.lane;
    const bf16* PROJ = (const bf16*)(F.ws + WS_PROJ); const float* ODN = (const float*)(F.ws + WS_ODN); const float* OGLA = (const float*)(F.ws + WS_OGLA);
    bf16* ONDN = (bf16*)(F.ws + WS_ONDN); bf16* ONGLA = (bf16*)(F.ws + WS_ONGLA);
    const f32x2 wd = *(const GAS f32x2*)(F.in[I_DN_NORM] + 2 * lane); const f32x4 wg = *(const GAS f32x4*)(F.in[I_GL_NORM] + 4 * lane);
    for (int tg = gw; tg < M; tg += NGW) {
        f32x2 v[16]; unsigned z[16]; f32x4 u[8]; v2u r[8];
#pragma unroll
        for (int h = 0; h < 16; ++h) { v[h] = *(const GAS f32x2*)(ODN + (size_t)tg * DN_VAL + h * 128 + 2 * lane); z[h] = *(const GAS unsigned*)(PROJ + (size_t)tg * PN + PC_Z + h * 128 + 2 * lane); }
#pragma unroll
        for (int h = 0; h < 8; ++h) { u[h] = *(const GAS f32x4*)(OGLA + (size_t)tg * GL_VAL + h * 256 + 4 * lane); r[h] = *(const GAS v2u*)(PROJ + (size_t)tg * PN + PC_GR + h * 256 + 4 * lane); }
#pragma unroll
        for (int h = 0; h < 16; ++h) { const float rstd = 1.0f / sqrtf(wave_sum(v[h].x * v[h].x + v[h].y * v[h].y) * (1.f / 128.f) + EPS);
            *(GAS unsigned*)(ONDN + (size_t)tg * DN_VAL + h * 128 + 2 * lane) = pk2(v[h].x * rstd * wd.x * silu_fast(bflo(z[h])), v[h].y * rstd * wd.y * silu_fast(bfhi(z[h]))); }
#pragma unroll
        for (int h = 0; h < 8; ++h) { const float rstd = 1.0f / sqrtf(wave_sum((u[h].x * u[h].x + u[h].y * u[h].y) + (u[h].z * u[h].z + u[h].w * u[h].w)) * (1.f / 256.f) + EPS);
            v2u ob; ob.x = pk2(u[h].x * rstd * wg.x * silu_fast(bflo(r[h].x)), u[h].y * rstd * wg.y * silu_fast(bfhi(r[h].x))); ob.y = pk2(u[h].z * rstd * wg.z * silu_fast(bflo(r[h].y)), u[h].w * rstd * wg.w * silu_fast(bfhi(r[h].y)));
            *(GAS v2u*)(ONGLA + (size_t)tg * GL_VAL + h * 256 + 4 * lane) = ob; }
    }
}

__device__ __forceinline__ void p9_glu_fixup(Frame& F) {
    bf16* HID = (bf16*)(F.ws + WS_HID); const float* GTAIL = (const float*)(F.ws + WS_GTAIL); const float* GHEAD = (const float*)(F.ws + WS_GHEAD); const float* UHEAD = (const float*)(F.ws + WS_UHEAD);
    const float* cw = F.in[I_FFN_CW]; const float* cb = F.in[I_FFN_CB];
    const int gt = F.vcu * (NWAVES * 64) + F.tid, NT = F.G * NWAVES * 64;
    constexpr int CG = DFF / 4;
    for (int id = gt; id < (M / 256) * 2 * CG; id += NT) {
        const int pm = id / (2 * CG), rr = (id / CG) & 1, c0 = 4 * (id % CG);
        const bool first = (pm & 7) == 0;
        const f32x4 z = (f32x4){0.f, 0.f, 0.f, 0.f};
        const f32x4 t0 = first ? z : *(const GAS f32x4*)(GTAIL + ((size_t)(first ? 0 : pm - 1) * 2 + 0) * DFF + c0), t1 = first ? z : *(const GAS f32x4*)(GTAIL + ((size_t)(first ? 0 : pm - 1) * 2 + 1) * DFF + c0);
        const f32x4 h0 = *(const GAS f32x4*)(GHEAD + ((size_t)pm * 2 + 0) * DFF + c0), h1 = *(const GAS f32x4*)(GHEAD + ((size_t)pm * 2 + 1) * DFF + c0);
        const f32x4 up = *(const GAS f32x4*)(UHEAD + ((size_t)pm * 2 + rr) * DFF + c0);
        const f32x4 w0 = *(const GAS f32x4*)(cw + c0), w1 = *(const GAS f32x4*)(cw + DFF + c0), w2 = *(const GAS f32x4*)(cw + 2 * DFF + c0), bb = *(const GAS f32x4*)(cb + c0);
        const f32x4 g2 = rr ? t1 : t0, g1 = rr ? h0 : t1, g0 = rr ? h1 : h0;
        const f32x4 y = bb + w0 * g2 + w1 * g1 + w2 * g0;
        v2u o; o.x = pk2(silu_fast(y.x) * up.x, silu_fast(y.y) * up.y); o.y = pk2(silu_fast(y.z) * up.z, silu_fast(y.w) * up.w);
        *(GAS v2u*)(HID + (size_t)(pm * 256 + rr) * DFF + c0) = o;
    }
}

#ifndef MK_ONE_LAUNCH
#define MK_ONE_LAUNCH 0
#endif
constexpr int N_PHASES = 12;
struct Args { const float* in[19]; float* out; unsigned char* ws; int ph_lo, ph_hi; };
__global__ void __launch_bounds__(NWAVES * 64, 2) mk_fwd(Args args) {
    extern __shared__ __attribute__((aligned(16))) unsigned char lds[];
    Frame F;
    F.lds = (LAS unsigned char*)lds;
    F.MISC = (volatile LAS unsigned*)(F.lds + MISC_OFF);
    F.tid = threadIdx.x; F.lane = F.tid & 63; F.wave = __builtin_amdgcn_readfirstlane(F.tid >> 6);
    F.G = gridDim.x; { const int bx = blockIdx.x; F.vcu = (F.G % 8 == 0) ? (bx % 8) * (F.G / 8) + bx / 8 : bx; }
    F.ws = args.ws; F.ctl = (gu32*)(args.ws + WS_CTL); F.out = args.out;
#pragma unroll
    for (int i = 0; i < 19; ++i) F.in[i] = args.in[i];
    for (int u = F.tid; u < (LDS_BYTES - LDSCTL_OFF) / 4; u += NWAVES * 64) ((LAS unsigned*)(F.lds + LDSCTL_OFF))[u] = 0u;
    __syncthreads();
    XcdBarrier bar; bar.bar = (unsigned*)(F.ctl + CW_BAR); bar.x = 0; bar.st = nullptr;
    if (MK_ONE_LAUNCH) bar = xcd_barrier_post((unsigned*)(F.ctl + CW_BAR), F.MISC + 8);
    const int lo = args.ph_lo, hi = args.ph_hi;
#define IN(k) (lo <= (k) && (k) < hi)
#define SEAM(k) do { if (IN(k) && IN((k) + 1)) xcd_barrier(bar); } while (0)
    bf16* H = (bf16*)(F.ws + WS_H); bf16* PROJ = (bf16*)(F.ws + WS_PROJ);

#ifndef PROBE_MASK
#define PROBE_MASK 0
#endif
#define RUN_PHASE(k, ...) do { if (IN(k)) { __VA_ARGS__ } if ((PROBE_MASK >> (k)) & 1) { if (IN(k)) { __VA_ARGS__ } } } while (0)
    RUN_PHASE(0, p0_prologue(F);); SEAM(0);
    RUN_PHASE(1,
        p1_skinny(F);
        pg8::Gemm g{H, (const bf16*)(F.ws + WS_WIN), M, PN, D}; pg8::StaticOrder S; S.init(M, PN, F.G, (int)blockIdx.x);
        pg8::Epi<pg8::EPI_BF16> E{PROJ, PN, nullptr, 0, nullptr, 0, nullptr, 0};
        pg8::gemm_phase<pg8::Epi<pg8::EPI_BF16>, pg8::StaticOrder, true, true>(F.lds + RING_OFF, g, S, E);
    ); SEAM(1);
    RUN_PHASE(2, p2_prep(F);); SEAM(2);
    RUN_PHASE(3,
        for (int task = F.vcu; task < 256; task += F.G) {
            if (task < 128) {
#if CHUNK_DN
                scan_task<true>(F, task >> 1, task & 1);
#else
                if (task < 32) p3_scan_naive(F, task);
#endif
            } else {
#if CHUNK_GLA
                scan_task<false>(F, (task - 128) >> 2, (task - 128) & 3);
#else
                if (task < 160) p3_scan_naive(F, task - 96);
#endif
            }
        }
    ); SEAM(3);
    RUN_PHASE(4, p4_gated_norm(F);); SEAM(4);
    RUN_PHASE(5,
        { pg8::Gemm g{(const bf16*)(F.ws + WS_ONDN), (const bf16*)(F.ws + WS_WBDN), M, D, DN_VAL}; pg8::StaticOrder S; S.init(M, D, F.G, (int)blockIdx.x);
          pg8::Epi<pg8::EPI_BRA> E{nullptr, 0, (float*)(F.ws + WS_TMP), D, nullptr, 0, PROJ + PC_GATE_DN, PN};
          pg8::gemm_phase<pg8::Epi<pg8::EPI_BRA>, pg8::StaticOrder, true, true>(F.lds + RING_OFF, g, S, E); }
        { pg8::Gemm g{(const bf16*)(F.ws + WS_ONGLA), (const bf16*)(F.ws + WS_WBGLA), M, D, GL_VAL}; pg8::StaticOrder S; S.init(M, D, F.G, (int)blockIdx.x);
          pg8::Epi<pg8::EPI_BRB> E{(bf16*)(F.ws + WS_MERGED), D, (float*)(F.ws + WS_TMP), D, nullptr, 0, PROJ + PC_GATE_GLA, PN};
          pg8::gemm_phase<pg8::Epi<pg8::EPI_BRB>, pg8::StaticOrder, true, true>(F.lds + RING_OFF, g, S, E); }
    ); SEAM(5);
    RUN_PHASE(6,
        pg8::Gemm g{(const bf16*)(F.ws + WS_MERGED), (const bf16*)(F.ws + WS_WOUT), M, D, D}; pg8::StaticOrder S; S.init(M, D, F.G, (int)blockIdx.x);
        pg8::Epi<pg8::EPI_RES> E{nullptr, 0, (float*)(F.ws + WS_X1), D, F.in[I_X], D, nullptr, 0};
        pg8::gemm_phase<pg8::Epi<pg8::EPI_RES>, pg8::StaticOrder, true, true>(F.lds + RING_OFF, g, S, E);
    ); SEAM(6);
    RUN_PHASE(7, { const int gw = F.vcu * NWAVES + F.wave; const int NGW = F.G * NWAVES; const float* X1 = (const float*)(F.ws + WS_X1);
        for (int m = gw; m < M; m += NGW) rms_row(X1 + (size_t)m * D, F.in[I_NORM_FFN], H + (size_t)m * D, nullptr, F.lane); }); SEAM(7);
    RUN_PHASE(8,
        pg8::Gemm g{H, (const bf16*)(F.ws + WS_WFIN), M, NGU, D}; pg8::StaticOrder S; S.init(M, NGU, F.G, (int)blockIdx.x);
        pg8::EpiGlu E{(bf16*)(F.ws + WS_HID), DFF, F.in[I_FFN_CW], F.in[I_FFN_CB], DFF, (float*)(F.ws + WS_GTAIL), (float*)(F.ws + WS_GHEAD), (float*)(F.ws + WS_UHEAD), (LAS float*)(F.lds + XL_OFF)};
        pg8::gemm_phase<pg8::EpiGlu, pg8::StaticOrder, true, true>(F.lds + RING_OFF, g, S, E);
    ); SEAM(8);
    RUN_PHASE(9, p9_glu_fixup(F);); SEAM(9);
    RUN_PHASE(10,
        pg8::Gemm g{(const bf16*)(F.ws + WS_HID), (const bf16*)(F.ws + WS_WFOUT), M, D, DFF}; pg8::StaticOrder S; S.init(M, D, F.G, (int)blockIdx.x);
        pg8::Epi<pg8::EPI_RES> E{nullptr, 0, F.out, D, (const float*)(F.ws + WS_X1), D, nullptr, 0};
        pg8::gemm_phase<pg8::Epi<pg8::EPI_RES>, pg8::StaticOrder, true, true>(F.lds + RING_OFF, g, S, E);
    ); SEAM(10);
    if (IN(11)) { const int gw = F.vcu * NWAVES + F.wave, NGW = F.G * NWAVES;
        for (int m = gw; m < M; m += NGW) rms_row(F.out + (size_t)m * D, F.in[I_NORM_FIN], nullptr, F.out + (size_t)m * D, F.lane); }
#undef IN
#undef SEAM
}

extern "C" void kernel_launch(void* const* d_in, const int* in_sizes, int n_in, void* d_out, int out_size, void* d_ws, size_t ws_size, hipStream_t stream) {
    static int grid = 0;
    if (grid == 0) {
        if (n_in != 19 || in_sizes[0] != M * D || out_size != M * D || ws_size < WS_END) { fprintf(stderr, "kernel_launch: unexpected shapes: n_in %d in0 %d out %d ws %zu (need %zu)\n", n_in, n_in > 0 ? in_sizes[0] : -1, out_size, ws_size, (size_t)WS_END); grid = -1; return; }
        int dev = 0, cus = 0, per_cu = 0;
        if (hipGetDevice(&dev) != hipSuccess || hipDeviceGetAttribute(&cus, hipDeviceAttributeMultiprocessorCount, dev) != hipSuccess) { grid = -1; return; }
        if (hipFuncSetAttribute((const void*)mk_fwd, hipFuncAttributeMaxDynamicSharedMemorySize, LDS_BYTES) != hipSuccess) { fprintf(stderr, "kernel_launch: hipFuncSetAttribute failed\n"); grid = -1; return; }
        if (hipOccupancyMaxActiveBlocksPerMultiprocessor(&per_cu, (const void*)mk_fwd, NWAVES * 64, LDS_BYTES) != hipSuccess || per_cu < 1) fprintf(stderr, "kernel_launch: occupancy query says %d\n", per_cu);
        (void)hipGetLastError();
        grid = cus;
    }
    if (grid < 0) return;
    if (hipMemsetAsync((char*)d_ws + WS_CTL, 0, CTL_ZERO_BYTES, stream) != hipSuccess) return;
    Args a{};
    for (int i = 0; i < 19; ++i) a.in[i] = (const float*)d_in[i];
    a.out = (float*)d_out; a.ws = (unsigned char*)d_ws;
#if MK_ONE_LAUNCH
    a.ph_lo = 0; a.ph_hi = N_PHASES;
    hipLaunchKernelGGL(mk_fwd, dim3(grid), dim3(NWAVES * 64), LDS_BYTES, stream, a);
#else
    for (int p = 0; p < N_PHASES; ++p) { a.ph_lo = p; a.ph_hi = p + 1; hipLaunchKernelGGL(mk_fwd, dim3(grid), dim3(NWAVES * 64), LDS_BYTES, stream, a); }
#endif
}
```

Baseline: 4.424 ms.

## Fuse FFN RMSNorm into out-proj epilogue and GLU GEMM; retune prep kernels

The residual epilogue of the output projection now writes the bf16 copy of x1 directly and accumulates per-row sum of squares with fixed-point atomics. The FFN norm weight is folded into the transposed FFN-in weights, and the row rsqrt scale is applied in the GLU epilogue. This removes the separate RMSNorm phase and one grid barrier. Separately, the weight transpose uses vectorised loads, the DeltaNet prep keeps its decay and beta values in registers via shuffles and reorders its conv loads, and kernel pointers are reloaded from LDS per phase, presumably to ease register pressure. The GEMM input is now the un-normalised x1 rounded to bf16, which may shift numerics, and the atomics add contention.

```diff
diff --git a/kernel.hip b/kernel.hip
--- a/kernel.hip
+++ b/kernel.hip
@@ -62,11 +62,39 @@
     }
 };
 
+struct EpiRes2 {
+    static constexpr bool PERM = true, AFTER_DRAIN = false;
+    float* X1; bf16_t* Xb; const float* R; int ld; unsigned long long* ssq;
+    __device__ __forceinline__ void operator()(const f32x4 (&acc)[2][2][4][2], const Unit& u, int wr, int wc, int fr, int fq) const {
+        const int row0 = u.pm * BM + wr * 64 + fr, col0 = u.pn * BM + wc * 32 + 8 * fq;
+#pragma unroll
+        for (int ai = 0; ai < 2; ++ai)
+#pragma unroll
+            for (int m = 0; m < 4; ++m) { const size_t row = (size_t)(row0 + ai * HALF + m * 16); float ss = 0.f;
+#pragma unroll
+                for (int bj = 0; bj < 2; ++bj) { const int col = col0 + bj * HALF; const float* t = R + row * ld + col;
+                    const f32x4 v0 = acc[ai][bj][m][0] + *(const f32x4*)t, v1 = acc[ai][bj][m][1] + *(const f32x4*)(t + 4);
+                    float* o = X1 + row * ld + col; *(f32x4*)o = v0; *(f32x4*)(o + 4) = v1;
+                    u32x4 w; w.x = cvt_pk_bf16(v0[0], v0[1]); w.y = cvt_pk_bf16(v0[2], v0[3]); w.z = cvt_pk_bf16(v1[0], v1[1]); w.w = cvt_pk_bf16(v1[2], v1[3]);
+                    *(u32x4*)(Xb + row * ld + col) = w;
+                    ss += (v0[0] * v0[0] + v0[1] * v0[1]) + (v0[2] * v0[2] + v0[3] * v0[3]) + (v1[0] * v1[0] + v1[1] * v1[1]) + (v1[2] * v1[2] + v1[3] * v1[3]); }
+                ss += __shfl_xor(ss, 16); ss += __shfl_xor(ss, 32);
+                if (fq == 0) atomicAdd(ssq + row, (unsigned long long)(ss * 16777216.0f + 0.5f));
+                asm volatile("" ::: "memory"); }
+    }
+};
+
 struct EpiGlu {
     static constexpr bool PERM = true, AFTER_DRAIN = false;
-    bf16_t* HID; int ldh; const float* cw; const float* cb; int nch; float* GTAIL; float* GHEAD; float* UHEAD; PG8_LAS float* xl;
-    __device__ __forceinline__ void operator()(const f32x4 (&acc)[2][2][4][2], const Unit& u, int wr, int wc, int fr, int fq) const {
+    bf16_t* HID; int ldh; const float* cw; const float* cb; int nch; float* GTAIL; float* GHEAD; float* UHEAD; PG8_LAS float* xl; const unsigned long long* ssq;
+    __device__ __forceinline__ void operator()(f32x4 (&acc)[2][2][4][2], const Unit& u, int wr, int wc, int fr, int fq) const {
         const int ch0 = u.pn * 128 + wc * 32 + 8 * fq;
+#pragma unroll
+        for (int ai = 0; ai < 2; ++ai)
+#pragma unroll
+            for (int m = 0; m < 4; ++m) { const float rs = 1.0f / sqrtf((float)ssq[u.pm * BM + ai * HALF + wr * 64 + m * 16 + fr] * (1.0f / (16777216.0f * 4096.0f)) + 1e-6f);
+#pragma unroll
+                for (int bj = 0; bj < 2; ++bj) { acc[ai][bj][m][0] *= rs; acc[ai][bj][m][1] *= rs; } }
         if (fr >= 14) {
 #pragma unroll
             for (int ai = 0; ai < 2; ++ai) { PG8_LAS float* d = xl + ((wr * 4 + wc) * 2 + ai) * 64 + (fr - 14) * 32 + 8 * fq; *(PG8_LAS f32x4*)d = acc[ai][0][3][0]; *(PG8_LAS f32x4*)(d + 4) = acc[ai][0][3][1]; }
@@ -250,10 +278,12 @@
 static_assert(WS_PROJ + (size_t)M * PN * 2 <= WS_PSMALL && WS_GU + (size_t)M * NGU * 2 <= WS_PSMALL && WS_HID + (size_t)M * DFF * 2 <= WS_WSM, "ws map (activations)");
 static_assert(WS_X1 + (size_t)M * D * 4 <= WS_ONDN, "ws map (x1)");
 constexpr size_t WS_GTAIL = WS_MERGED, WS_GHEAD = WS_MERGED + 4 * MiB, WS_UHEAD = WS_MERGED + 8 * MiB;
+constexpr size_t WS_SSQ = WS_CTL + 256 * 1024;
 constexpr int CW_BAR = 4096;
 
 constexpr int RING_OFF = 0, RING_BYTES = 131072;
 constexpr int LDSCTL_OFF = RING_BYTES, MISC_OFF = LDSCTL_OFF + 320;
+constexpr int PTR_OFF = LDSCTL_OFF + 512;
 constexpr int XL_OFF = LDSCTL_OFF + 1024;
 constexpr int LDS_BYTES = 147456;
 
@@ -364,13 +394,31 @@
 };
 enum { I_X = 0, I_NORM_MIX, I_W_IN, I_DN_CONV, I_DN_ALOG, I_DN_DTB, I_DN_NORM, I_GL_WA2, I_GL_BA, I_GL_NORM, I_W_BDN, I_W_BGLA, I_W_OUT, I_NORM_FFN, I_W_FIN, I_FFN_CW, I_FFN_CB, I_W_FOUT, I_NORM_FIN };
 
-__device__ __forceinline__ void transpose_item(const float* W, size_t ldw, int k0, int sn0, bf16* WT, size_t ldk, int dn0, LAS float* scr, int lane) {
-#pragma unroll 8
-    for (int i = 0; i < 32; ++i) { const int kk = 2 * i + (lane >> 5); scr[kk * 33 + (lane & 31)] = W[(size_t)(k0 + kk) * ldw + sn0 + (lane & 31)]; }
+__device__ __forceinline__ unsigned long long lds_ptr_get(Frame& F, int i) {
+    const volatile LAS unsigned* p = (const volatile LAS unsigned*)(F.lds + PTR_OFF) + 2 * i;
+    const unsigned lo = __builtin_amdgcn_readfirstlane(p[0]), hi = __builtin_amdgcn_readfirstlane(p[1]);
+    return ((unsigned long long)hi << 32) | lo;
+}
+__device__ __forceinline__ void frame_reload(Frame& F) {
+#pragma unroll
+    for (int i = 0; i < 19; ++i) F.in[i] = (const float*)lds_ptr_get(F, i);
+    F.out = (float*)lds_ptr_get(F, 19); F.ws = (unsigned char*)lds_ptr_get(F, 20); F.ctl = (gu32*)(F.ws + WS_CTL);
+}
+
+__device__ __forceinline__ void transpose_item(const float* W, size_t ldw, int k0, int sn0, bf16* WT, size_t ldk, int dn0, LAS float* scr, int lane, const float* ksc) {
+    const int nq = lane & 7, kr = lane >> 3;
+    f32x4 v[8];
+#pragma unroll
+    for (int i = 0; i < 8; ++i) v[i] = *(const GAS f32x4*)(W + (size_t)(k0 + 8 * i + kr) * ldw + sn0 + 4 * nq);
+    if (ksc) {
+#pragma unroll
+        for (int i = 0; i < 8; ++i) v[i] *= ksc[k0 + 8 * i + kr]; }
+#pragma unroll
+    for (int i = 0; i < 8; ++i) { LAS float* d = scr + (8 * i + kr) * 33 + 4 * nq; d[0] = v[i].x; d[1] = v[i].y; d[2] = v[i].z; d[3] = v[i].w; }
     LDS_WAIT(); asm volatile("" ::: "memory");
-    const int c = lane & 7;
-#pragma unroll
-    for (int j = 0; j < 4; ++j) { const int n = (lane >> 3) + 8 * j; const LAS float* s = scr + (8 * c) * 33 + n;
+    const int c = lane >> 3;
+#pragma unroll
+    for (int j = 0; j < 4; ++j) { const int n = (lane & 7) + 8 * j; const LAS float* s = scr + (8 * c) * 33 + n;
         v4u o; o.x = pk2(s[0 * 33], s[1 * 33]); o.y = pk2(s[2 * 33], s[3 * 33]); o.z = pk2(s[4 * 33], s[5 * 33]); o.w = pk2(s[6 * 33], s[7 * 33]);
         *(GAS v4u*)(WT + (size_t)(dn0 + n) * ldk + k0 + 8 * c) = o; }
     LDS_WAIT(); asm volatile("" ::: "memory");
@@ -405,14 +453,14 @@
     for (int it = gw; it < NITEMS; it += NGW) {
         int r = it;
         if (r < I_IN) { const int kb = r / NB_IN, nb = r % NB_IN, n0 = 32 * nb; const int sn0 = n0 + (n0 >= PC_GATE_DN ? 48 : (n0 >= PC_GQ ? 32 : 0));
-            transpose_item(F.in[I_W_IN], IN_COLS, 64 * kb, sn0, WIN, D, n0, scr, F.lane); continue; } r -= I_IN;
-        if (r < I_SM) { const int kb = r >> 1, nb = r & 1; transpose_item(F.in[I_W_IN], IN_COLS, 64 * kb, nb ? 14368 : 8192, WSM, D, 32 * nb, scr, F.lane); continue; } r -= I_SM;
-        if (r < I_BR) { const int kb = r / (D / 32), nb = r % (D / 32); transpose_item(F.in[I_W_BDN], D, 64 * kb, 32 * nb, WBDN, 2048, 32 * nb, scr, F.lane); continue; } r -= I_BR;
-        if (r < I_BR) { const int kb = r / (D / 32), nb = r % (D / 32); transpose_item(F.in[I_W_BGLA], D, 64 * kb, 32 * nb, WBGLA, 2048, 32 * nb, scr, F.lane); continue; } r -= I_BR;
-        if (r < I_OUT) { const int kb = r / (D / 32), nb = r % (D / 32); transpose_item(F.in[I_W_OUT], D, 64 * kb, 32 * nb, WOUT, D, 32 * nb, scr, F.lane); continue; } r -= I_OUT;
+            transpose_item(F.in[I_W_IN], IN_COLS, 64 * kb, sn0, WIN, D, n0, scr, F.lane, nullptr); continue; } r -= I_IN;
+        if (r < I_SM) { const int kb = r >> 1, nb = r & 1; transpose_item(F.in[I_W_IN], IN_COLS, 64 * kb, nb ? 14368 : 8192, WSM, D, 32 * nb, scr, F.lane, nullptr); continue; } r -= I_SM;
+        if (r < I_BR) { const int kb = r / (D / 32), nb = r % (D / 32); transpose_item(F.in[I_W_BDN], D, 64 * kb, 32 * nb, WBDN, 2048, 32 * nb, scr, F.lane, nullptr); continue; } r -= I_BR;
+        if (r < I_BR) { const int kb = r / (D / 32), nb = r % (D / 32); transpose_item(F.in[I_W_BGLA], D, 64 * kb, 32 * nb, WBGLA, 2048, 32 * nb, scr, F.lane, nullptr); continue; } r -= I_BR;
+        if (r < I_OUT) { const int kb = r / (D / 32), nb = r % (D / 32); transpose_item(F.in[I_W_OUT], D, 64 * kb, 32 * nb, WOUT, D, 32 * nb, scr, F.lane, nullptr); continue; } r -= I_OUT;
         if (r < I_FI) { const int kb = r / NB_FI, nb = r % NB_FI, n0 = 32 * nb, j = n0 >> 8, i = n0 & 255; const int sn0 = (i < 128) ? (128 * j + i) : (DFF + 128 * j + (i - 128));
-            transpose_item(F.in[I_W_FIN], NGU, 64 * kb, sn0, WFIN, D, n0, scr, F.lane); continue; } r -= I_FI;
-        { const int kb = r / (D / 32), nb = r % (D / 32); transpose_item(F.in[I_W_FOUT], D, 64 * kb, 32 * nb, WFOUT, DFF, 32 * nb, scr, F.lane); }
+            transpose_item(F.in[I_W_FIN], NGU, 64 * kb, sn0, WFIN, D, n0, scr, F.lane, F.in[I_NORM_FFN]); continue; } r -= I_FI;
+        { const int kb = r / (D / 32), nb = r % (D / 32); transpose_item(F.in[I_W_FOUT], D, 64 * kb, 32 * nb, WFOUT, DFF, 32 * nb, scr, F.lane, nullptr); }
     }
     bf16* H = (bf16*)(F.ws + WS_H);
     for (int m = gw; m < M; m += NGW) rms_row(F.in[I_X] + (size_t)m * D, F.in[I_NORM_MIX], H + (size_t)m * D, nullptr, F.lane);
@@ -448,17 +496,22 @@
 __device__ __forceinline__ void dn_conv16(const bf16* P, const float* cw, int tg, int t, int col, float (&y)[16]) {
 #pragma unroll
     for (int c = 0; c < 16; ++c) y[c] = 0.f;
+    v4u x0[4], x1[4];
 #pragma unroll
     for (int i = 0; i < 4; ++i) {
-        const bool ok = (t - 3 + i >= 0); const float m = ok ? 1.f : 0.f;
-        const bf16* src = P + (size_t)(ok ? tg - 3 + i : tg) * PN + PC_QKV + col;
-        const v4u x0 = *(const GAS v4u*)src, x1 = *(const GAS v4u*)(src + 8);
+        const bf16* src = P + (size_t)((t - 3 + i >= 0) ? tg - 3 + i : tg) * PN + PC_QKV + col;
+        x0[i] = *(const GAS v4u*)src; x1[i] = *(const GAS v4u*)(src + 8);
+    }
+#pragma unroll
+    for (int i = 0; i < 4; ++i) {
+        const float m = (t - 3 + i >= 0) ? 1.f : 0.f;
         const float* w = cw + (size_t)i * DN_QKV + col;
         const f32x4 w0 = *(const GAS f32x4*)w * m, w1 = *(const GAS f32x4*)(w + 4) * m, w2 = *(const GAS f32x4*)(w + 8) * m, w3 = *(const GAS f32x4*)(w + 12) * m;
-        y[0] += w0.x * bflo(x0.x); y[1] += w0.y * bfhi(x0.x); y[2] += w0.z * bflo(x0.y); y[3] += w0.w * bfhi(x0.y);
-        y[4] += w1.x * bflo(x0.z); y[5] += w1.y * bfhi(x0.z); y[6] += w1.z * bflo(x0.w); y[7] += w1.w * bfhi(x0.w);
-        y[8] += w2.x * bflo(x1.x); y[9] += w2.y * bfhi(x1.x); y[10] += w2.z * bflo(x1.y); y[11] += w2.w * bfhi(x1.y);
-        y[12] += w3.x * bflo(x1.z); y[13] += w3.y * bfhi(x1.z); y[14] += w3.z * bflo(x1.w); y[15] += w3.w * bfhi(x1.w);
+        y[0] += w0.x * bflo(x0[i].x); y[1] += w0.y * bfhi(x0[i].x); y[2] += w0.z * bflo(x0[i].y); y[3] += w0.w * bfhi(x0[i].y);
+        y[4] += w1.x * bflo(x0[i].z); y[5] += w1.y * bfhi(x0[i].z); y[6] += w1.z * bflo(x0[i].w); y[7] += w1.w * bfhi(x0[i].w);
+        y[8] += w2.x * bflo(x1[i].x); y[9] += w2.y * bfhi(x1[i].x); y[10] += w2.z * bflo(x1[i].y); y[11] += w2.w * bfhi(x1[i].y);
+        y[12] += w3.x * bflo(x1[i].z); y[13] += w3.y * bfhi(x1[i].z); y[14] += w3.z * bflo(x1[i].w); y[15] += w3.w * bfhi(x1[i].w);
+        asm volatile("" ::: "memory");
     }
 #pragma unroll
     for (int c = 0; c < 16; ++c) y[c] = silu_fast(y[c]);
@@ -466,51 +519,57 @@
 
 constexpr int LP_KN = 0, LP_QN = 17408, LP_KB = 34816, LP_KDT = 52224, LP_RHS = 0, LP_A = 70656, LP_BV = 87040, LP_BETA = 87296;
 __device__ __forceinline__ void dn_prep_chunk(Frame& F, int ch) {
-    const int tid = F.tid, lane = F.lane, wave = F.wave, fr = lane & 15, fq = lane >> 4;
+    int tid = F.tid; asm volatile("" : "+v"(tid));
+    const int lane = tid & 63, wave = F.wave, fr = lane & 15, fq = lane >> 4;
     const int h = ch & 15, bn = ch >> 4, n = bn & 31, b = bn >> 5, tg0 = b * SEQ + n * 64;
     const size_t id = (size_t)((b * DN_H + h) * 32 + n);
     LAS unsigned char* L = F.lds + RING_OFF;
     LAS bf16* Kn = (LAS bf16*)(L + LP_KN); LAS bf16* Qn = (LAS bf16*)(L + LP_QN); LAS bf16* KB = (LAS bf16*)(L + LP_KB); LAS bf16* KDTl = (LAS bf16*)(L + LP_KDT);
-    LAS float* RHS = (LAS float*)(L + LP_RHS); LAS float* Al = (LAS float*)(L + LP_A); LAS float* bv = (LAS float*)(L + LP_BV); LAS float* betav = (LAS float*)(L + LP_BETA);
+    LAS float* RHS = (LAS float*)(L + LP_RHS); LAS float* Al = (LAS float*)(L + LP_A);
     const bf16* PROJ = (const bf16*)(F.ws + WS_PROJ); const float* PS = (const float*)(F.ws + WS_PSMALL);
     bf16* DW = (bf16*)(F.ws + WS_DW) + id * 8192; bf16* DQE = (bf16*)(F.ws + WS_DQE) + id * 8192; bf16* DKT = (bf16*)(F.ws + WS_DKT) + id * 8192;
     bf16* DAT = (bf16*)(F.ws + WS_DAT) + id * 4096; float* DU = (float*)(F.ws + WS_DU) + id * 8192; float* DDL = (float*)(F.ws + WS_DDL);
-    if (tid < 64) {
-        const int tg = tg0 + tid;
-        float g = -expf(F.in[I_DN_ALOG][h]) * softplus_f(PS[(size_t)tg * PSM + 16 + h] + F.in[I_DN_DTB][h]);
-#pragma unroll
-        for (int o = 1; o < 64; o <<= 1) { const float tt = __shfl_up(g, o); if (lane >= o) g += tt; }
-        bv[tid] = g; betav[tid] = sigmoid_f(PS[(size_t)tg * PSM + h]);
-    }
+    float gp, betal;
+    { const int tgl = tg0 + lane;
+      gp = -expf(F.in[I_DN_ALOG][h]) * softplus_f(PS[(size_t)tgl * PSM + 16 + h] + F.in[I_DN_DTB][h]);
+#pragma unroll
+      for (int o = 1; o < 64; o <<= 1) { const float tt = __shfl_up(gp, o); if (lane >= o) gp += tt; }
+      betal = sigmoid_f(PS[(size_t)tgl * PSM + h]); }
     const int row = tid >> 3, cg = tid & 7, t = n * 64 + row, tg = tg0 + row, c0 = 16 * cg;
-    float q[16], k[16], v[16];
-    dn_conv16(PROJ, F.in[I_DN_CONV], tg, t, h * 128 + c0, q); asm volatile("" ::: "memory");
-    dn_conv16(PROJ, F.in[I_DN_CONV], tg, t, 2048 + h * 128 + c0, k); asm volatile("" ::: "memory");
-    dn_conv16(PROJ, F.in[I_DN_CONV], tg, t, 4096 + h * 128 + c0, v);
-    float sq = 0.f, sk = 0.f;
-#pragma unroll
-    for (int c = 0; c < 16; ++c) { sq += q[c] * q[c]; sk += k[c] * k[c]; }
-    sq += __shfl_xor(sq, 1); sq += __shfl_xor(sq, 2); sq += __shfl_xor(sq, 4);
-    sk += __shfl_xor(sk, 1); sk += __shfl_xor(sk, 2); sk += __shfl_xor(sk, 4);
-    const float iq = QSCALE / sqrtf(sq + EPS), ik = 1.0f / sqrtf(sk + EPS);
-#pragma unroll
-    for (int c = 0; c < 16; ++c) { q[c] *= iq; k[c] *= ik; }
-    __syncthreads();
-    const float bt = bv[row], bl = bv[63], beta = betav[row], eb = __expf(bt), ekd = __expf(bl - bt);
+    const float bt = __shfl(gp, row), bl = __shfl(gp, 63), beta = __shfl(betal, row), eb = __expf(bt), ekd = __expf(bl - bt);
+    float k[16], v[16];
+    {
+        float q[16], tmp[16];
+        dn_conv16(PROJ, F.in[I_DN_CONV], tg, t, h * 128 + c0, q);
+        float sq = 0.f;
+#pragma unroll
+        for (int c = 0; c < 16; ++c) sq += q[c] * q[c];
+        sq += __shfl_xor(sq, 1); sq += __shfl_xor(sq, 2); sq += __shfl_xor(sq, 4);
+        const float iq = QSCALE * __builtin_amdgcn_rsqf(sq + EPS);
+#pragma unroll
+        for (int c = 0; c < 16; ++c) { q[c] *= iq; tmp[c] = q[c] * eb; }
+        *(LAS v4u*)(Qn + row * PQ + c0) = pack8(q); *(LAS v4u*)(Qn + row * PQ + c0 + 8) = pack8(q + 8);
+        *(GAS v4u*)(DQE + row * 128 + c0) = pack8(tmp); *(GAS v4u*)(DQE + row * 128 + c0 + 8) = pack8(tmp + 8);
+        asm volatile("" ::: "memory");
+    }
     {
         float tmp[16];
+        dn_conv16(PROJ, F.in[I_DN_CONV], tg, t, 2048 + h * 128 + c0, k);
+        float sk = 0.f;
+#pragma unroll
+        for (int c = 0; c < 16; ++c) sk += k[c] * k[c];
+        sk += __shfl_xor(sk, 1); sk += __shfl_xor(sk, 2); sk += __shfl_xor(sk, 4);
+        const float ik = __builtin_amdgcn_rsqf(sk + EPS);
+#pragma unroll
+        for (int c = 0; c < 16; ++c) { k[c] *= ik; tmp[c] = k[c] * beta; }
         *(LAS v4u*)(Kn + row * PQ + c0) = pack8(k); *(LAS v4u*)(Kn + row * PQ + c0 + 8) = pack8(k + 8);
-        *(LAS v4u*)(Qn + row * PQ + c0) = pack8(q); *(LAS v4u*)(Qn + row * PQ + c0 + 8) = pack8(q + 8);
-#pragma unroll
-        for (int c = 0; c < 16; ++c) tmp[c] = k[c] * beta;
         *(LAS v4u*)(KB + row * PQ + c0) = pack8(tmp); *(LAS v4u*)(KB + row * PQ + c0 + 8) = pack8(tmp + 8);
 #pragma unroll
         for (int c = 0; c < 16; ++c) KDTl[(c0 + c) * PT + row] = (bf16)f2bf(k[c] * ekd);
-#pragma unroll
-        for (int c = 0; c < 16; ++c) tmp[c] = q[c] * eb;
-        *(GAS v4u*)(DQE + row * 128 + c0) = pack8(tmp); *(GAS v4u*)(DQE + row * 128 + c0 + 8) = pack8(tmp + 8);
-        if (tid == 0) DDL[id] = expf(bl);
-    }
+        asm volatile("" ::: "memory");
+    }
+    dn_conv16(PROJ, F.in[I_DN_CONV], tg, t, 4096 + h * 128 + c0, v);
+    if (tid == 0) DDL[id] = __expf(bl);
     __syncthreads();
     {
         const int rb = wave >> 1;
@@ -525,10 +584,10 @@
                 kk[c2] = MFMA16(a, b1, kk[c2]); qk[c2] = MFMA16(a, b2, qk[c2]); }
         }
 #pragma unroll
-        for (int c2 = 0; c2 < 2; ++c2) { const int cb = (wave & 1) * 2 + c2, i = 16 * cb + fr, j0 = 16 * rb + 4 * fq; const float bi = bv[i];
+        for (int c2 = 0; c2 < 2; ++c2) { const int cb = (wave & 1) * 2 + c2, i = 16 * cb + fr, j0 = 16 * rb + 4 * fq; const float bi = __shfl(gp, i);
             f32x4 av; float at[4];
 #pragma unroll
-            for (int r = 0; r < 4; ++r) { const int j = j0 + r; const float dec = (i >= j) ? __expf(bi - bv[j]) : 0.f; av[r] = (i > j) ? kk[c2][r] * dec : 0.f; at[r] = (i >= j) ? qk[c2][r] * dec : 0.f; }
+            for (int r = 0; r < 4; ++r) { const int j = j0 + r; const float bj = __shfl(gp, j); const float dec = (i >= j) ? __expf(bi - bj) : 0.f; av[r] = (i > j) ? kk[c2][r] * dec : 0.f; at[r] = (i >= j) ? qk[c2][r] * dec : 0.f; }
             *(LAS f32x4*)(Al + i * 64 + j0) = av;
             v2u w; w.x = pk2(at[0], at[1]); w.y = pk2(at[2], at[3]); *(GAS v2u*)(DAT + i * 64 + j0) = w; }
 #pragma unroll
@@ -544,13 +603,15 @@
     __syncthreads();
     if (wave < 4) {
         const int c = 64 * wave + lane;
+        unsigned abase = LP_A; asm volatile("" : "+v"(abase));
+        const LAS float* Av = (const LAS float*)(L + abase);
         float X[64];
 #pragma unroll
         for (int i = 0; i < 64; ++i) {
             float x0 = RHS[i * 256 + c], x1 = 0.f, x2 = 0.f, x3 = 0.f;
 #pragma unroll
             for (int j4 = 0; j4 < i; j4 += 4) {
-                const f32x4 a = *(const LAS f32x4*)(Al + i * 64 + j4);
+                const f32x4 a = *(const LAS f32x4*)(Av + i * 64 + j4);
                 x0 -= a.x * X[j4];
                 if (j4 + 1 < i) x1 -= a.y * X[j4 + 1];
                 if (j4 + 2 < i) x2 -= a.z * X[j4 + 2];
@@ -559,12 +620,12 @@
             X[i] = (x0 + x1) + (x2 + x3);
             asm volatile("" ::: "memory");
         }
-        if (wave < 2) {
-#pragma unroll
-            for (int i = 0; i < 64; ++i) DW[i * 128 + c] = (bf16)f2bf(-X[i]);
-        } else {
-#pragma unroll
-            for (int i = 0; i < 64; ++i) DU[i * 128 + (c - 128)] = X[i];
+        if (wave < 2) { bf16* pw = DW + c;
+#pragma unroll
+            for (int i = 0; i < 64; ++i) { *pw = (bf16)f2bf(-X[i]); pw += 128; asm volatile("" : "+v"(pw)); }
+        } else { float* pu = DU + (c - 128);
+#pragma unroll
+            for (int i = 0; i < 64; ++i) { *pu = X[i]; pu += 128; asm volatile("" : "+v"(pu)); }
         }
     }
     __syncthreads();
@@ -572,7 +633,8 @@
 
 constexpr int LG_QE = 0, LG_KE = 17408, LG_VT = 34816, LG_LR = 71680, LG_TOT = 75776;
 __device__ __forceinline__ void gla_prep_chunk(Frame& F, int ch) {
-    const int tid = F.tid, lane = F.lane, wave = F.wave, fr = lane & 15, fq = lane >> 4;
+    int tid = F.tid; asm volatile("" : "+v"(tid));
+    const int lane = tid & 63, wave = F.wave, fr = lane & 15, fq = lane >> 4;
     const int h = ch & 7, bn = ch >> 3, n = bn & 31, b = bn >> 5, tg0 = b * SEQ + n * 64;
     const size_t id = (size_t)((b * GL_H + h) * 32 + n);
     LAS unsigned char* L = F.lds + RING_OFF;
@@ -893,22 +955,24 @@
     F.MISC = (volatile LAS unsigned*)(F.lds + MISC_OFF);
     F.tid = threadIdx.x; F.lane = F.tid & 63; F.wave = __builtin_amdgcn_readfirstlane(F.tid >> 6);
     F.G = gridDim.x; { const int bx = blockIdx.x; F.vcu = (F.G % 8 == 0) ? (bx % 8) * (F.G / 8) + bx / 8 : bx; }
-    F.ws = args.ws; F.ctl = (gu32*)(args.ws + WS_CTL); F.out = args.out;
-#pragma unroll
-    for (int i = 0; i < 19; ++i) F.in[i] = args.in[i];
     for (int u = F.tid; u < (LDS_BYTES - LDSCTL_OFF) / 4; u += NWAVES * 64) ((LAS unsigned*)(F.lds + LDSCTL_OFF))[u] = 0u;
     __syncthreads();
+    if (F.tid == 0) { LAS unsigned long long* P = (LAS unsigned long long*)(F.lds + PTR_OFF);
+#pragma unroll
+        for (int i = 0; i < 19; ++i) P[i] = (unsigned long long)args.in[i];
+        P[19] = (unsigned long long)args.out; P[20] = (unsigned long long)args.ws; }
+    __syncthreads();
+    frame_reload(F);
     XcdBarrier bar; bar.bar = (unsigned*)(F.ctl + CW_BAR); bar.x = 0; bar.st = nullptr;
     if (MK_ONE_LAUNCH) bar = xcd_barrier_post((unsigned*)(F.ctl + CW_BAR), F.MISC + 8);
     const int lo = args.ph_lo, hi = args.ph_hi;
 #define IN(k) (lo <= (k) && (k) < hi)
-#define SEAM(k) do { if (IN(k) && IN((k) + 1)) xcd_barrier(bar); } while (0)
-    bf16* H = (bf16*)(F.ws + WS_H); bf16* PROJ = (bf16*)(F.ws + WS_PROJ);
+#define SEAM(k) do { if (IN(k) && IN((k) + 1) && (k) != 7) xcd_barrier(bar); } while (0)
 
 #ifndef PROBE_MASK
 #define PROBE_MASK 0
 #endif
-#define RUN_PHASE(k, ...) do { if (IN(k)) { __VA_ARGS__ } if ((PROBE_MASK >> (k)) & 1) { if (IN(k)) { __VA_ARGS__ } } } while (0)
+#define RUN_PHASE(k, ...) do { if (IN(k)) { frame_reload(F); bf16* H = (bf16*)(F.ws + WS_H); bf16* PROJ = (bf16*)(F.ws + WS_PROJ); (void)H; (void)PROJ; __VA_ARGS__ } if ((PROBE_MASK >> (k)) & 1) { if (IN(k)) { frame_reload(F); bf16* H = (bf16*)(F.ws + WS_H); bf16* PROJ = (bf16*)(F.ws + WS_PROJ); (void)H; (void)PROJ; __VA_ARGS__ } } } while (0)
     RUN_PHASE(0, p0_prologue(F);); SEAM(0);
     RUN_PHASE(1,
         p1_skinny(F);
@@ -945,14 +1009,12 @@
     ); SEAM(5);
     RUN_PHASE(6,
         pg8::Gemm g{(const bf16*)(F.ws + WS_MERGED), (const bf16*)(F.ws + WS_WOUT), M, D, D}; pg8::StaticOrder S; S.init(M, D, F.G, (int)blockIdx.x);
-        pg8::Epi<pg8::EPI_RES> E{nullptr, 0, (float*)(F.ws + WS_X1), D, F.in[I_X], D, nullptr, 0};
-        pg8::gemm_phase<pg8::Epi<pg8::EPI_RES>, pg8::StaticOrder, true, true>(F.lds + RING_OFF, g, S, E);
+        pg8::EpiRes2 E{(float*)(F.ws + WS_X1), H, F.in[I_X], D, (unsigned long long*)(F.ws + WS_SSQ)};
+        pg8::gemm_phase<pg8::EpiRes2, pg8::StaticOrder, true, true>(F.lds + RING_OFF, g, S, E);
     ); SEAM(6);
-    RUN_PHASE(7, { const int gw = F.vcu * NWAVES + F.wave; const int NGW = F.G * NWAVES; const float* X1 = (const float*)(F.ws + WS_X1);
-        for (int m = gw; m < M; m += NGW) rms_row(X1 + (size_t)m * D, F.in[I_NORM_FFN], H + (size_t)m * D, nullptr, F.lane); }); SEAM(7);
     RUN_PHASE(8,
         pg8::Gemm g{H, (const bf16*)(F.ws + WS_WFIN), M, NGU, D}; pg8::StaticOrder S; S.init(M, NGU, F.G, (int)blockIdx.x);
-        pg8::EpiGlu E{(bf16*)(F.ws + WS_HID), DFF, F.in[I_FFN_CW], F.in[I_FFN_CB], DFF, (float*)(F.ws + WS_GTAIL), (float*)(F.ws + WS_GHEAD), (float*)(F.ws + WS_UHEAD), (LAS float*)(F.lds + XL_OFF)};
+        pg8::EpiGlu E{(bf16*)(F.ws + WS_HID), DFF, F.in[I_FFN_CW], F.in[I_FFN_CB], DFF, (float*)(F.ws + WS_GTAIL), (float*)(F.ws + WS_GHEAD), (float*)(F.ws + WS_UHEAD), (LAS float*)(F.lds + XL_OFF), (const unsigned long long*)(F.ws + WS_SSQ)};
         pg8::gemm_phase<pg8::EpiGlu, pg8::StaticOrder, true, true>(F.lds + RING_OFF, g, S, E);
     ); SEAM(8);
     RUN_PHASE(9, p9_glu_fixup(F);); SEAM(9);
@@ -961,7 +1023,7 @@
         pg8::Epi<pg8::EPI_RES> E{nullptr, 0, F.out, D, (const float*)(F.ws + WS_X1), D, nullptr, 0};
         pg8::gemm_phase<pg8::Epi<pg8::EPI_RES>, pg8::StaticOrder, true, true>(F.lds + RING_OFF, g, S, E);
     ); SEAM(10);
-    if (IN(11)) { const int gw = F.vcu * NWAVES + F.wave, NGW = F.G * NWAVES;
+    if (IN(11)) { frame_reload(F); const int gw = F.vcu * NWAVES + F.wave, NGW = F.G * NWAVES;
         for (int m = gw; m < M; m += NGW) rms_row(F.out + (size_t)m * D, F.in[I_NORM_FIN], nullptr, F.out + (size_t)m * D, F.lane); }
 #undef IN
 #undef SEAM
```

After: 4.398 ms. No clear change (-0.6%).
